# Optimization experiments

Hardware: AMD Instinct MI355X
Metric: run time of the kernel (lower is better)

Reference implementation:

```python
"""Hybrid YOCO-style decoder trunk: RG-LRU layers (self-decoder) followed by forgetting-attention layers (cross-decoder).

Inputs:  x (BATCH, SEQ, D_MODEL) float32 residual stream, mem (BATCH, 256, D_MODEL) float32 memory tokens, plus weights.
Output:  (BATCH, SEQ, D_MODEL).
Layers 0..N_A-1 (mixer A): RMSNorm -> one combined projection [lru-x | lru-gate | mem-query] -> causal conv4 + RG-LRU (gelu gated)
  in parallel with 4-head memory cross-attention -> concat -> one output projection -> residual; RMSNorm -> PEER -> residual.
After the last A layer (including its PEER): one shared K / V / forget-gate projection of the stream (QK-normed keys,
  cumulative log forget gates), reused by every B layer.
Layers N_A..DEPTH-1 (mixer B): RMSNorm -> one combined projection [fox-query | mem-query] -> causal forgetting attention
  against the shared K/V in 128-query blocks, in parallel with memory cross-attention -> concat -> one output projection
  -> residual; RMSNorm -> PEER -> residual.
"""
import jax, jax.numpy as jnp
from jax import lax

D_MODEL = 2048
BATCH = 4
SEQ = 4096
DEPTH = 2

HEAD_DIM = 128
MIX_WIDTH = D_MODEL
MEM_WIDTH = D_MODEL // 4
N_MEM_HEADS = MEM_WIDTH // HEAD_DIM
N_MEM = 256
LRU_WIDTH = MIX_WIDTH - MEM_WIDTH
N_LRU_BLOCKS = LRU_WIDTH // HEAD_DIM
FOX_WIDTH = MIX_WIDTH - MEM_WIDTH
N_FOX_HEADS = FOX_WIDTH // HEAD_DIM
CONV_WIDTH = 4
LRU_C = 8.0
BLOCK_Q = 128
PEER_HEADS = 8
N_KEYS = 128
N_EXPERTS = N_KEYS * N_KEYS
PEER_TOPK = 16
D_QUERY = 256
PEER_HALF = D_QUERY // 2
PEER_CHUNK = 128
N_A_LAYERS = (DEPTH + 1) // 2
N_B_LAYERS = DEPTH // 2
RMS_EPS = 1e-6


def rmsnorm(x, g):
    xf = x.astype(jnp.float32)
    y = xf * lax.rsqrt(jnp.mean(xf * xf, axis=-1, keepdims=True) + RMS_EPS)
    return (y * g.astype(jnp.float32)).astype(x.dtype)


def causal_conv(x, w, b):
    c = x.shape[-1]
    y = lax.conv_general_dilated(x, w[:, None, :], window_strides=(1,), padding=((CONV_WIDTH - 1, 0),),
                                 dimension_numbers=('NWC', 'WIO', 'NWC'), feature_group_count=c)
    return y + b


def rg_lru(x, gate_w, gate_b, lam):
    b_, s_, c_ = x.shape
    xb = x.reshape(b_, s_, N_LRU_BLOCKS, HEAD_DIM)
    gates = (jnp.einsum('bsnc,ncg->bsng', xb, gate_w) + gate_b).astype(jnp.float32)
    r = jax.nn.sigmoid(gates[..., :HEAD_DIM]).reshape(b_, s_, c_)
    i = jax.nn.sigmoid(gates[..., HEAD_DIM:]).reshape(b_, s_, c_)
    log_a = -LRU_C * r * jax.nn.softplus(-lam.astype(jnp.float32))
    a = jnp.exp(log_a)
    u = jnp.sqrt(-jnp.expm1(2.0 * log_a)) * (i * x.astype(jnp.float32))

    def combine(left, right):
        a1, b1 = left
        a2, b2 = right
        return a1 * a2, a2 * b1 + b2

    _, h = lax.associative_scan(combine, (a, u), axis=1)
    return h.astype(x.dtype)


def mem_attention(qm, mem_n, w_kv, q_g, k_g):
    b_, s_, _ = qm.shape
    kv = mem_n @ w_kv
    k = rmsnorm(kv[..., :MEM_WIDTH].reshape(b_, N_MEM, N_MEM_HEADS, HEAD_DIM), k_g)
    v = kv[..., MEM_WIDTH:].reshape(b_, N_MEM, N_MEM_HEADS, HEAD_DIM)
    q = rmsnorm(qm.reshape(b_, s_, N_MEM_HEADS, HEAD_DIM), q_g)
    s = jnp.einsum('bshd,bmhd->bhsm', q, k).astype(jnp.float32) * (HEAD_DIM ** -0.5)
    p = jax.nn.softmax(s, axis=-1)
    o = jnp.einsum('bhsm,bmhd->bshd', p.astype(v.dtype), v)
    return o.reshape(b_, s_, MEM_WIDTH)


def shared_kv(x, norm_g, w_kvf, b_f, k_g):
    b_, s_, _ = x.shape
    z = rmsnorm(x, norm_g) @ w_kvf
    k = rmsnorm(z[..., :FOX_WIDTH].reshape(b_, s_, N_FOX_HEADS, HEAD_DIM), k_g)
    v = z[..., FOX_WIDTH:2 * FOX_WIDTH].reshape(b_, s_, N_FOX_HEADS, HEAD_DIM)
    log_f = jax.nn.log_sigmoid((z[..., 2 * FOX_WIDTH:] + b_f).astype(jnp.float32))
    c = jnp.cumsum(log_f, axis=1).transpose(0, 2, 1)
    return k, v, c


def forgetting_attention(q, k, v, c):
    b_, s_, h_, d_ = q.shape
    n_blocks = s_ // BLOCK_Q
    qb = q.reshape(b_, n_blocks, BLOCK_Q, h_, d_).transpose(1, 0, 2, 3, 4)
    cb = c.reshape(b_, h_, n_blocks, BLOCK_Q).transpose(2, 0, 1, 3)
    key_pos = jnp.arange(s_)

    def one_block(args):
        qi, ci, blk = args
        s = jnp.einsum('bqhd,bkhd->bhqk', qi, k).astype(jnp.float32) * (HEAD_DIM ** -0.5)
        s = s + ci[..., :, None] - c[:, :, None, :]
        q_pos = blk * BLOCK_Q + jnp.arange(BLOCK_Q)
        mask = key_pos[None, :] <= q_pos[:, None]
        s = jnp.where(mask, s, -jnp.inf)
        p = jax.nn.softmax(s, axis=-1)
        return jnp.einsum('bhqk,bkhd->bqhd', p.astype(v.dtype), v)

    out = lax.map(one_block, (qb, cb, jnp.arange(n_blocks)))
    return out.transpose(1, 0, 2, 3, 4).reshape(b_, s_, h_ * d_)


def peer(h, w_q, subkeys, u, v):
    b_, s_, d_ = h.shape
    t_ = b_ * s_
    hf = h.reshape(t_, d_)
    q = (hf @ w_q).reshape(t_, PEER_HEADS, 2, PEER_HALF)
    scores = jnp.einsum('thpc,hpkc->thpk', q, subkeys).astype(jnp.float32)
    top_s, top_i = lax.top_k(scores, PEER_TOPK)
    cand_s = top_s[:, :, 0, :, None] + top_s[:, :, 1, None, :]
    cand_i = top_i[:, :, 0, :, None] * N_KEYS + top_i[:, :, 1, None, :]
    best_s, best_j = lax.top_k(cand_s.reshape(t_, PEER_HEADS, PEER_TOPK * PEER_TOPK), PEER_TOPK)
    idx = jnp.take_along_axis(cand_i.reshape(t_, PEER_HEADS, PEER_TOPK * PEER_TOPK), best_j, axis=-1)
    g = jax.nn.softmax(best_s, axis=-1).astype(h.dtype)
    n_sel = PEER_HEADS * PEER_TOPK
    n_chunks = t_ // PEER_CHUNK

    def one_chunk(args):
        xc, ic, gc = args
        act = jax.nn.gelu(jnp.einsum('ced,cd->ce', u[ic], xc))
        return jnp.einsum('ce,ced->cd', gc * act, v[ic])

    out = lax.map(one_chunk, (hf.reshape(n_chunks, PEER_CHUNK, d_),
                              idx.reshape(n_chunks, PEER_CHUNK, n_sel),
                              g.reshape(n_chunks, PEER_CHUNK, n_sel)))
    return out.reshape(b_, s_, d_)


def setup_inputs(seed: int = 0) -> dict:
    key = jax.random.key(seed)
    ks = jax.random.split(key, 32)
    f32 = jnp.float32
    nrm = lambda k, shape, scale: jax.random.normal(k, shape, f32) * scale
    gain = lambda k, shape: 1.0 + 0.02 * jax.random.normal(k, shape, f32)
    a0 = jax.random.uniform(ks[8], (N_A_LAYERS, LRU_WIDTH), f32, 0.9, 0.999) ** (1.0 / LRU_C)
    return {
        "x": nrm(ks[0], (BATCH, SEQ, D_MODEL), 1.0),
        "mem": nrm(ks[1], (BATCH, N_MEM, D_MODEL), 1.0),
        "a_norm_g": gain(ks[2], (N_A_LAYERS, D_MODEL)),
        "a_w_in": nrm(ks[3], (N_A_LAYERS, D_MODEL, 2 * LRU_WIDTH + MEM_WIDTH), D_MODEL ** -0.5),
        "a_conv_w": nrm(ks[4], (N_A_LAYERS, CONV_WIDTH, LRU_WIDTH), CONV_WIDTH ** -0.5),
        "a_conv_b": nrm(ks[5], (N_A_LAYERS, LRU_WIDTH), 0.02),
        "a_gate_w": nrm(ks[6], (N_A_LAYERS, N_LRU_BLOCKS, HEAD_DIM, 2 * HEAD_DIM), HEAD_DIM ** -0.5),
        "a_gate_b": nrm(ks[7], (N_A_LAYERS, N_LRU_BLOCKS, 2 * HEAD_DIM), 0.02),
        "a_lambda": jnp.log(a0) - jnp.log1p(-a0),
        "a_w_out": nrm(ks[9], (N_A_LAYERS, MIX_WIDTH, D_MODEL), MIX_WIDTH ** -0.5),
        "s_norm_g": gain(ks[10], (D_MODEL,)),
        "s_w_kvf": nrm(ks[11], (D_MODEL, 2 * FOX_WIDTH + N_FOX_HEADS), D_MODEL ** -0.5),
        "s_b_f": 2.0 + 0.5 * jax.random.normal(ks[12], (N_FOX_HEADS,), f32),
        "s_k_norm_g": gain(ks[13], (HEAD_DIM,)),
        "b_norm_g": gain(ks[14], (N_B_LAYERS, D_MODEL)),
        "b_w_in": nrm(ks[15], (N_B_LAYERS, D_MODEL, FOX_WIDTH + MEM_WIDTH), D_MODEL ** -0.5),
        "b_q_norm_g": gain(ks[16], (N_B_LAYERS, HEAD_DIM)),
        "b_w_out": nrm(ks[17], (N_B_LAYERS, MIX_WIDTH, D_MODEL), MIX_WIDTH ** -0.5),
        "m_norm_g": gain(ks[18], (DEPTH, D_MODEL)),
        "m_w_kv": nrm(ks[19], (DEPTH, D_MODEL, 2 * MEM_WIDTH), D_MODEL ** -0.5),
        "m_q_norm_g": gain(ks[20], (DEPTH, HEAD_DIM)),
        "m_k_norm_g": gain(ks[21], (DEPTH, HEAD_DIM)),
        "p_norm_g": gain(ks[22], (DEPTH, D_MODEL)),
        "p_w_q": nrm(ks[23], (DEPTH, D_MODEL, PEER_HEADS * D_QUERY), D_MODEL ** -0.5),
        "p_subkeys": nrm(ks[24], (DEPTH, PEER_HEADS, 2, N_KEYS, PEER_HALF), PEER_HALF ** -0.5),
        "p_u": nrm(ks[25], (DEPTH, N_EXPERTS, D_MODEL), D_MODEL ** -0.5),
        "p_v": nrm(ks[26], (DEPTH, N_EXPERTS, D_MODEL), (PEER_HEADS * PEER_TOPK) ** -0.5),
    }


def reference(x, mem, a_norm_g, a_w_in, a_conv_w, a_conv_b, a_gate_w, a_gate_b, a_lambda, a_w_out,
              s_norm_g, s_w_kvf, s_b_f, s_k_norm_g, b_norm_g, b_w_in, b_q_norm_g, b_w_out,
              m_norm_g, m_w_kv, m_q_norm_g, m_k_norm_g, p_norm_g, p_w_q, p_subkeys, p_u, p_v):
    b_, s_, _ = x.shape
    k_sh = v_sh = c_sh = None
    for layer in range(DEPTH):
        mem_n = rmsnorm(mem, m_norm_g[layer])
        if layer < N_A_LAYERS:
            i = layer
            z = rmsnorm(x, a_norm_g[i]) @ a_w_in[i]
            xb = causal_conv(z[..., :LRU_WIDTH], a_conv_w[i], a_conv_b[i])
            yb = z[..., LRU_WIDTH:2 * LRU_WIDTH]
            qm = z[..., 2 * LRU_WIDTH:]
            main = rg_lru(xb, a_gate_w[i], a_gate_b[i], a_lambda[i]) * jax.nn.gelu(yb)
            w_out = a_w_out[i]
        else:
            if layer == N_A_LAYERS:
                k_sh, v_sh, c_sh = shared_kv(x, s_norm_g, s_w_kvf, s_b_f, s_k_norm_g)
            j = layer - N_A_LAYERS
            z = rmsnorm(x, b_norm_g[j]) @ b_w_in[j]
            q = rmsnorm(z[..., :FOX_WIDTH].reshape(b_, s_, N_FOX_HEADS, HEAD_DIM), b_q_norm_g[j])
            qm = z[..., FOX_WIDTH:]
            main = forgetting_attention(q, k_sh, v_sh, c_sh)
            w_out = b_w_out[j]
        mo = mem_attention(qm, mem_n, m_w_kv[layer], m_q_norm_g[layer], m_k_norm_g[layer])
        x = x + jnp.concatenate([main, mo], axis=-1) @ w_out
        x = x + peer(rmsnorm(x, p_norm_g[layer]), p_w_q[layer], p_subkeys[layer], p_u[layer], p_v[layer])
    return x
```

## Files before the change

### kernel.hip

```cpp
#include <hip/hip_runtime.h>
#include <hip/hip_cooperative_groups.h>
#include <cstdio>
#include <cstdint>
namespace cg = cooperative_groups;

#define LAS __attribute__((address_space(3)))
#define GAS __attribute__((address_space(1)))
typedef unsigned short bf16_t;
typedef short bf16x8 __attribute__((ext_vector_type(8)));
typedef short s16x4 __attribute__((ext_vector_type(4)));
typedef float f32x4 __attribute__((ext_vector_type(4)));
typedef float f32x2 __attribute__((ext_vector_type(2)));
typedef float f32x16 __attribute__((ext_vector_type(16)));
typedef unsigned u32x4 __attribute__((ext_vector_type(4)));
typedef unsigned u32x2 __attribute__((ext_vector_type(2)));
typedef _Float16 h2 __attribute__((ext_vector_type(2)));

constexpr int NB = 4, SEQ = 4096, T = NB * SEQ, DM = 2048, LRU = 1536, MEMW = 512, NMEM = 256, NH = 12, HD = 128;
constexpr int NIN0 = 3584, NL1 = 5120, NEXP = 16384, NMROW = NB * NMEM;
constexpr float EPS = 1e-6f;
constexpr int NTHREADS = 512, NWAVES = 8;

constexpr size_t MiB = 1u << 20;
constexpr size_t O_CTL = 0;
constexpr size_t O_WIN0 = 1 * MiB;
constexpr size_t O_WOUT0 = O_WIN0 + 14 * MiB;
constexpr size_t O_WL1 = O_WOUT0 + 8 * MiB;
constexpr size_t O_WOUT1 = O_WL1 + 20 * MiB;
constexpr size_t O_WQ0 = O_WOUT1 + 8 * MiB;
constexpr size_t O_WQ1 = O_WQ0 + 8 * MiB;
constexpr size_t O_WMKV = O_WQ1 + 8 * MiB;
constexpr size_t O_WGATE = O_WMKV + 8 * MiB;
constexpr size_t O_SUBK = O_WGATE + 1 * MiB;
constexpr size_t O_WF = O_SUBK + 1 * MiB;
constexpr size_t O_SMALL = O_WF + 1 * MiB;
constexpr size_t O_RS1 = O_SMALL;
constexpr size_t O_LOGF = O_SMALL + 64 * 1024;
constexpr size_t O_CC = O_LOGF + 768 * 1024;
constexpr size_t O_GG = O_CC + 768 * 1024;
constexpr size_t O_SPL = O_GG + 4096;
constexpr size_t O_TSC = O_SPL + 8192;
constexpr size_t O_ROWSS = O_SMALL + 2 * MiB;
constexpr size_t O_RSP = O_ROWSS + 2 * MiB;
constexpr size_t O_QMSS = O_RSP;
constexpr size_t O_MKSS = O_QMSS + 1 * MiB;
constexpr size_t O_SSL1 = O_MKSS + 1 * MiB;
constexpr size_t O_CARRY = O_SSL1 + 7 * MiB;
constexpr size_t O_MEMN = O_CARRY + 3 * MiB;
constexpr size_t O_MKV = O_MEMN + 8 * MiB;
constexpr size_t O_IDX = O_MKV + 20 * MiB;
constexpr size_t O_GW = O_IDX + 8 * MiB;
constexpr size_t O_TAB = O_GW + 8 * MiB;
constexpr size_t TAB_NIB = (size_t)8 * 16384 * 128, TAB_ONE = TAB_NIB + (size_t)16384 * 16 + 786432;
constexpr size_t O_XS16 = O_TAB + 128 * MiB;
constexpr size_t O_CAT = O_XS16 + 64 * MiB;
constexpr size_t O_ZX = O_CAT + 64 * MiB;
constexpr size_t O_X8 = O_ZX;
constexpr size_t O_GY = O_ZX + 48 * MiB;
constexpr size_t O_LOGFP = O_GY + 48 * MiB;
constexpr size_t O_QM = O_LOGFP;
constexpr size_t O_XC = O_QM + 16 * MiB;
constexpr size_t O_X4 = O_XC;
constexpr size_t O_SX = O_XC + 32 * MiB;
constexpr size_t O_AA = O_XC + 48 * MiB;
constexpr size_t O_PART = O_AA;
constexpr size_t O_UU = O_AA + 96 * MiB;
constexpr size_t O_W8 = O_UU;
constexpr size_t O_Q16 = O_UU + 96 * MiB;
constexpr size_t O_ZL1 = O_Q16 + 64 * MiB;
constexpr size_t WS_END = O_ZL1 + 160 * MiB;
static_assert(WS_END <= 1024 * MiB, "workspace map");

__device__ __forceinline__ unsigned cvtpk(float lo, float hi) { unsigned r; asm volatile("v_cvt_pk_bf16_f32 %0, %1, %2" : "=v"(r) : "v"(lo), "v"(hi)); return r; }
__device__ __forceinline__ float bf_lo(unsigned w) { return __uint_as_float(w << 16); }
__device__ __forceinline__ float bf_hi(unsigned w) { return __uint_as_float(w & 0xffff0000u); }
__device__ __forceinline__ float fast_exp(float x) { return __builtin_amdgcn_exp2f(x * 1.4426950408889634f); }
__device__ __forceinline__ float log1p_pos(float y) { const float ser = y * (1.f - y * (0.5f - y * (0.33333334f - 0.25f * y))); const float lg = __builtin_amdgcn_logf(1.f + y) * 0.6931471805599453f; return y < 0.03f ? ser : lg; }
__device__ __forceinline__ float one_minus_exp(float x) { const float ser = -x * (1.f + x * (0.5f + x * (0.16666667f + x * 0.041666668f))); const float big = 1.f - fast_exp(x); return x > -0.03f ? ser : big; }
__device__ __forceinline__ float sigmoidf_(float x) { return __builtin_amdgcn_rcpf(1.f + fast_exp(-x)); }
__device__ __forceinline__ float gelu_tanh(float x) { const float u = x * (1.f + 0.044715f * x * x); return x * __builtin_amdgcn_rcpf(1.f + __builtin_amdgcn_exp2f(u * (-2.f * 0.7978845608028654f * 1.4426950408889634f))); }
template <int CTRL> __device__ __forceinline__ float dppf(float v) { return __int_as_float(__builtin_amdgcn_update_dpp(0, __float_as_int(v), CTRL, 0xF, 0xF, true)); }
__device__ __forceinline__ float xsum16(float v) { auto r = __builtin_amdgcn_permlane16_swap(__float_as_uint(v), __float_as_uint(v), false, false); return __uint_as_float(r[0]) + __uint_as_float(r[1]); }
__device__ __forceinline__ float xsum32(float v) { auto r = __builtin_amdgcn_permlane32_swap(__float_as_uint(v), __float_as_uint(v), false, false); return __uint_as_float(r[0]) + __uint_as_float(r[1]); }
__device__ __forceinline__ float xmax16(float v) { auto r = __builtin_amdgcn_permlane16_swap(__float_as_uint(v), __float_as_uint(v), false, false); return fmaxf(__uint_as_float(r[0]), __uint_as_float(r[1])); }
__device__ __forceinline__ float xmax32(float v) { auto r = __builtin_amdgcn_permlane32_swap(__float_as_uint(v), __float_as_uint(v), false, false); return fmaxf(__uint_as_float(r[0]), __uint_as_float(r[1])); }
__device__ __forceinline__ float wave_sum(float v) {
    v += dppf<0xB1>(v); v += dppf<0x4E>(v); v += dppf<0x141>(v); v += dppf<0x140>(v);
    v = xsum16(v); v = xsum32(v); return v;
}
__device__ __forceinline__ float wave_max(float v) {
    v = fmaxf(v, dppf<0xB1>(v)); v = fmaxf(v, dppf<0x4E>(v)); v = fmaxf(v, dppf<0x141>(v)); v = fmaxf(v, dppf<0x140>(v));
    v = xmax16(v); v = xmax32(v); return v;
}

namespace pg8 {
constexpr int BM = 256, BK = 64, HALF = 128, HTB = HALF * BK * 2, STAGE_BYTES = 8 * HTB, NXCD = 8, WGM = 8;
__host__ __device__ __forceinline__ int lds_byte(int r, int c) { const int st = (r >> 4) * 2 + (c >> 5), rr = r & 15, cc = c & 31, ob = rr * 64 + cc * 2; return st * 1024 + (ob ^ (((ob >> 9) & 1) << 5)); }
__host__ __device__ __forceinline__ void stage_rc(int b, int& R, int& C) { const int st = b / 1024, sb = b % 1024, swz = sb ^ (((sb >> 9) & 1) << 5); R = (st >> 1) * 16 + swz / 64; C = (st & 1) * 32 + (swz % 64) / 2; }
__host__ __device__ __forceinline__ int perm32(int rho) { const int n = rho >> 4, i = rho & 15; return 8 * (i >> 2) + 4 * n + (i & 3); }

struct Unit { int pm, pn; };
struct Gemm { const GAS bf16_t* A; const GAS bf16_t* Bt; int M, N, K, lda, ldb, acol; };

struct StaticOrder {
    int nM, nN, nwg, G, c;
    __device__ void init(int M, int N, int G_, int c_) { nM = M / BM; nN = N / BM; nwg = nM * nN; G = G_; c = c_; }
    __device__ bool next(int i, Unit& u) const {
        const long L = (long)i * G + c; if (L >= nwg) return false;
        int wgid = (int)L; { const int q = nwg / NXCD, r = nwg % NXCD, xcd = wgid % NXCD, off = wgid / NXCD; wgid = (xcd < r ? xcd * (q + 1) : r * (q + 1) + (xcd - r) * q) + off; }
        const int nig = WGM * nN, gid = wgid / nig, fm = gid * WGM, gsz = (nM - fm) < WGM ? (nM - fm) : WGM;
        u.pm = fm + ((wgid % nig) % gsz); u.pn = (wgid % nig) / gsz; return true;
    }
};

typedef int v8i_t __attribute__((ext_vector_type(8)));
typedef int v4i_t __attribute__((ext_vector_type(4)));
template <class Epi, bool FP8>
__device__ __forceinline__ void gemm_phase(LAS unsigned char* lds, const Gemm g, const StaticOrder& S, const Epi& E, const int tid) {
    const int wid = __builtin_amdgcn_readfirstlane(tid >> 6), lane = tid & 63, wr = wid >> 2, wc = wid & 3, fr = lane & 15, fq = lane >> 4;
    const int K = g.K, nt = K / BK;
    unsigned voffA[2], voffB[2];
#pragma unroll
    for (int i = 0; i < 2; ++i) { int R, C; stage_rc(tid * 16 + i * 8192, R, C); const int Rb = (R & ~31) + perm32(R & 31);
        voffA[i] = (unsigned)(R * g.lda + C) * 2u; voffB[i] = (unsigned)(Rb * g.ldb + C) * 2u; }
    const size_t kstep = (size_t)(BK * 2);
    const size_t hstepA = (size_t)HALF * g.lda * 2, hstepB = (size_t)HALF * g.ldb * 2;
    const size_t tstepA = 2 * hstepA, tstepB = 2 * hstepB;
    const unsigned ldsw = (unsigned)wid * 1024u;
    const int aoff = lds_byte(wr * 64 + fr, fq * 8), boff = lds_byte(wc * 32 + fr, fq * 8);
#define PG8_SA(b, h) (((b) * 2 + (h)) * HTB)
#define PG8_SB(b, h) ((4 + (b) * 2 + (h)) * HTB)
#define PG8_STAGE(bufoff, gbase, voff) do { _Pragma("unroll") for (int _i = 0; _i < 2; ++_i) \
        __builtin_amdgcn_global_load_lds((const GAS unsigned*)((gbase) + (voff)[_i]), (LAS unsigned*)(lds + (bufoff) + ldsw + _i * 8192), 16, 0, 0); } while (0)
#define PG8_LD2(dst, off_) do { const u32x4 lo_ = *(const LAS u32x4*)(lds + (off_)), hi_ = *(const LAS u32x4*)(lds + (off_) + 1024); \
        dst = (v8i_t){(int)lo_.x, (int)lo_.y, (int)lo_.z, (int)lo_.w, (int)hi_.x, (int)hi_.y, (int)hi_.z, (int)hi_.w}; } while (0)
#define PG8_LDA(dst, b, h) do { _Pragma("unroll") for (int m = 0; m < 4; ++m) PG8_LD2(dst[m], PG8_SA(b, h) + aoff + m * 2048); } while (0)
#define PG8_LDB(dst, b, h) do { _Pragma("unroll") for (int n = 0; n < 2; ++n) PG8_LD2(dst[n], PG8_SB(b, h) + boff + n * 2048); } while (0)
#define PG8_HALF(v, k) ((k) ? __builtin_shufflevector(v, v, 4, 5, 6, 7) : __builtin_shufflevector(v, v, 0, 1, 2, 3))
#define PG8_MMA(ai, bj, At, Bt) do { __builtin_amdgcn_s_setprio(1); _Pragma("unroll") for (int m = 0; m < 4; ++m) _Pragma("unroll") for (int n = 0; n < 2; ++n) { \
        if constexpr (FP8) asm volatile("v_mfma_scale_f32_16x16x128_f8f6f4 %0, %1, %2, %0, %3, %4 op_sel_hi:[0,0,0]" : "+v"(acc[ai][bj][m][n]) : "v"(Bt[n]), "v"(At[m]), "v"(sc_w), "v"(sc_x));     \
        else { _Pragma("unroll") for (int k = 0; k < 2; ++k) { const v4i_t bh_ = PG8_HALF(Bt[n], k), ah_ = PG8_HALF(At[m], k); \
                acc[ai][bj][m][n] = __builtin_amdgcn_mfma_f32_16x16x32_bf16(__builtin_bit_cast(bf16x8, bh_), __builtin_bit_cast(bf16x8, ah_), acc[ai][bj][m][n], 0, 0, 0); } } } \
        __builtin_amdgcn_s_setprio(0); } while (0)
#define PG8_WAIT_V(n) asm volatile("s_waitcnt vmcnt(" #n ")" ::: "memory")
#define PG8_WAIT_L(n) asm volatile("s_waitcnt lgkmcnt(" #n ")" ::: "memory")
#define PG8_BAR __builtin_amdgcn_s_barrier()
#define PG8_SCHED __builtin_amdgcn_sched_barrier(0)
    Unit cur, nxt; int ui = 0;
    if (!S.next(0, cur)) return;
    f32x4 acc[2][2][4][2];
#pragma unroll
    for (int a = 0; a < 2; ++a)
#pragma unroll
        for (int b = 0; b < 2; ++b)
#pragma unroll
            for (int m = 0; m < 4; ++m)
#pragma unroll
                for (int n = 0; n < 2; ++n) acc[a][b][m][n] = (f32x4){0.f, 0.f, 0.f, 0.f};
    v8i_t At[4], B0[2], B1[2];
    const int sc_w = 121, sc_x = 127;
    const GAS char* cA = (const GAS char*)g.A + (size_t)cur.pm * tstepA + (size_t)cur.pn * g.acol * 2; const GAS char* cB = (const GAS char*)g.Bt + (size_t)cur.pn * tstepB;
    PG8_STAGE(PG8_SB(0, 0), cB, voffB); PG8_STAGE(PG8_SB(0, 1), cB + hstepB, voffB); PG8_STAGE(PG8_SA(0, 0), cA, voffA); PG8_STAGE(PG8_SA(0, 1), cA + hstepA, voffA);
    if (wr == 1) PG8_BAR;
    PG8_WAIT_V(2); PG8_BAR;
    PG8_STAGE(PG8_SB(1, 0), cB + kstep, voffB); PG8_STAGE(PG8_SA(1, 0), cA + kstep, voffA); PG8_STAGE(PG8_SB(1, 1), cB + hstepB + kstep, voffB);
    PG8_WAIT_V(6); PG8_BAR;
    for (;;) {
        const bool has_next = S.next(ui + 1, nxt);
        const GAS char* nA = has_next ? (const GAS char*)g.A + (size_t)nxt.pm * tstepA + (size_t)nxt.pn * g.acol * 2 : cA; const GAS char* nB = has_next ? (const GAS char*)g.Bt + (size_t)nxt.pn * tstepB : cB;
        for (int t = 0; t < nt; t += 2) {
            const bool last = (t == nt - 2);
            const GAS char* a1 = cA + (size_t)(t + 1) * kstep;
            const GAS char* a2 = last ? nA : cA + (size_t)(t + 2) * kstep; const GAS char* b2 = last ? nB : cB + (size_t)(t + 2) * kstep;
            const GAS char* a3 = a2 + kstep; const GAS char* b3 = b2 + kstep;
            PG8_LDB(B0, 0, 0); PG8_LDB(B1, 0, 1); PG8_SCHED; PG8_LDA(At, 0, 0); PG8_STAGE(PG8_SA(1, 1), a1 + hstepA, voffA);
            PG8_WAIT_V(8); PG8_WAIT_L(0); PG8_BAR; PG8_MMA(0, 0, At, B0); PG8_MMA(0, 1, At, B1); PG8_BAR; PG8_SCHED;
            PG8_LDA(At, 0, 1); PG8_STAGE(PG8_SB(0, 0), b2, voffB); PG8_STAGE(PG8_SB(0, 1), b2 + hstepB, voffB); PG8_STAGE(PG8_SA(0, 0), a2, voffA);
            PG8_WAIT_V(8); PG8_WAIT_L(0); PG8_BAR; PG8_MMA(1, 0, At, B0); PG8_MMA(1, 1, At, B1); PG8_BAR; PG8_SCHED;
            PG8_LDB(B0, 1, 0); PG8_LDB(B1, 1, 1); PG8_SCHED; PG8_LDA(At, 1, 0); PG8_STAGE(PG8_SA(0, 1), a2 + hstepA, voffA);
            PG8_WAIT_V(8); PG8_WAIT_L(0); PG8_BAR; PG8_MMA(0, 0, At, B0); PG8_MMA(0, 1, At, B1); PG8_BAR; PG8_SCHED;
            PG8_LDA(At, 1, 1); PG8_STAGE(PG8_SB(1, 0), b3, voffB); PG8_STAGE(PG8_SB(1, 1), b3 + hstepB, voffB); PG8_STAGE(PG8_SA(1, 0), a3, voffA);
            PG8_WAIT_V(8); PG8_WAIT_L(0); PG8_BAR; PG8_MMA(1, 0, At, B0); PG8_MMA(1, 1, At, B1); PG8_BAR; PG8_SCHED;
        }
        if (wr == 0) PG8_BAR;
        { int ln_; asm volatile("v_mbcnt_lo_u32_b32 %0, -1, 0\n\tv_mbcnt_hi_u32_b32 %0, -1, %0" : "=v"(ln_));
          E(acc, cur, wr, wc, ln_ & 15, ln_ >> 4); }
        if (!has_next) break;
#pragma unroll
        for (int a = 0; a < 2; ++a)
#pragma unroll
            for (int b = 0; b < 2; ++b)
#pragma unroll
                for (int m = 0; m < 4; ++m)
#pragma unroll
                    for (int n = 0; n < 2; ++n) acc[a][b][m][n] = (f32x4){0.f, 0.f, 0.f, 0.f};
        cur = nxt; cA = nA; cB = nB; ++ui;
        if (wr == 1) PG8_BAR;
    }
    PG8_WAIT_V(0);
    PG8_BAR;
#undef PG8_SA
#undef PG8_SB
#undef PG8_STAGE
#undef PG8_LDA
#undef PG8_LDB
#undef PG8_LD2
#undef PG8_HALF
#undef PG8_MMA
#undef PG8_WAIT_V
#undef PG8_WAIT_L
#undef PG8_BAR
#undef PG8_SCHED
}
}

enum { EM_IN0 = 0, EM_MKV = 1, EM_GATE = 2, EM_RES = 3, EM_PQ = 4, EM_L1 = 5 };
struct Epi {
    int mode;
    GAS unsigned char* ws;
    const GAS float* resid;
    GAS float* outf;
    GAS bf16_t* o16;
    GAS float* ssq;
    const GAS float* gate_b;
    typedef pg8::Unit Unit;
    __device__ __forceinline__ static void st8(GAS bf16_t* p, f32x4 v0, f32x4 v1) {
        u32x4 w; w.x = cvtpk(v0[0], v0[1]); w.y = cvtpk(v0[2], v0[3]); w.z = cvtpk(v1[0], v1[1]); w.w = cvtpk(v1[2], v1[3]); *(GAS u32x4*)p = w; }
    __device__ __forceinline__ static float sq8(f32x4 a, f32x4 b) { return (a[0] * a[0] + a[1] * a[1]) + (a[2] * a[2] + a[3] * a[3]) + (b[0] * b[0] + b[1] * b[1]) + (b[2] * b[2] + b[3] * b[3]); }
    __device__ __forceinline__ void operator()(f32x4 (&acc)[2][2][4][2], const Unit& u, int wr, int wc, int fr, int fq) const {
        const int row0 = u.pm * 256 + wr * 64 + fr;
        const int cin = wc * 32 + 8 * fq;
        if (mode == EM_IN0) {
            GAS bf16_t* base; int ld, colt; int kind;
            if (u.pn < 6) { base = (GAS bf16_t*)(ws + O_ZX); ld = LRU; colt = u.pn * 256; kind = 0; }
            else if (u.pn < 12) { base = (GAS bf16_t*)(ws + O_GY); ld = LRU; colt = (u.pn - 6) * 256; kind = 1; }
            else { base = (GAS bf16_t*)(ws + O_ZL1); ld = NL1; colt = 4608 + (u.pn - 12) * 256; kind = 2; }
            GAS float* qmss = (GAS float*)(ws + O_SSL1);
#pragma unroll
            for (int ai = 0; ai < 2; ++ai)
#pragma unroll
                for (int m = 0; m < 4; ++m) { const int row = row0 + ai * 128 + m * 16;
#pragma unroll
                    for (int bj = 0; bj < 2; ++bj) { f32x4 v0 = acc[ai][bj][m][0], v1 = acc[ai][bj][m][1];
                        if (kind == 1) {
#pragma unroll
                            for (int j = 0; j < 4; ++j) { v0[j] = gelu_tanh(v0[j]); v1[j] = gelu_tanh(v1[j]); } }
                        st8(base + (size_t)row * ld + colt + bj * 128 + cin, v0, v1);
                        if (kind == 2) { float s = sq8(v0, v1); s = xsum16(s); s = xsum32(s);
                            if (fq == 0) qmss[(size_t)row * 112 + (24 + (u.pn - 12) * 2 + bj) * 4 + wc] = s; } } }
        } else if (mode == EM_MKV) {
#pragma unroll
            for (int ai = 0; ai < 2; ++ai)
#pragma unroll
                for (int m = 0; m < 4; ++m) { const int row = row0 + ai * 128 + m * 16;
#pragma unroll
                    for (int bj = 0; bj < 2; ++bj) { const f32x4 v0 = acc[ai][bj][m][0], v1 = acc[ai][bj][m][1];
                        st8(o16 + (size_t)row * NL1 + u.pn * 256 + bj * 128 + cin, v0, v1);
                        if (u.pn < 2) { float s = sq8(v0, v1); s = xsum16(s); s = xsum32(s);
                            if (fq == 0) ssq[(size_t)row * 112 + (u.pn * 2 + bj) * 4 + wc] = s; } } }
        } else if (mode == EM_GATE) {
            const int ch = u.pn * 128 + cin;
            const GAS bf16_t* xc = (const GAS bf16_t*)(ws + O_XC); GAS _Float16* LA = (GAS _Float16*)(ws + O_AA); GAS _Float16* UH = (GAS _Float16*)(ws + O_UU);
            const GAS float* spl = (const GAS float*)(ws + O_SPL) + ch; const GAS float* gb = gate_b + u.pn * 256 + cin;
#pragma unroll
            for (int n = 0; n < 2; ++n) {
                const f32x4 sp = *(const GAS f32x4*)(spl + 4 * n), br = *(const GAS f32x4*)(gb + 4 * n), bi = *(const GAS f32x4*)(gb + 128 + 4 * n);
#pragma unroll
                for (int ai = 0; ai < 2; ++ai)
#pragma unroll
                    for (int m = 0; m < 4; ++m) { const int row = row0 + ai * 128 + m * 16;
                        const u32x2 xw = *(const GAS u32x2*)(xc + (size_t)row * LRU + ch + 4 * n);
                        const f32x4 xv = {bf_lo(xw.x), bf_hi(xw.x), bf_lo(xw.y), bf_hi(xw.y)};
                        float lav[4], uvv[4];
#pragma unroll
                        for (int j = 0; j < 4; ++j) { const float r = sigmoidf_(acc[ai][0][m][n][j] + br[j]), ig = sigmoidf_(acc[ai][1][m][n][j] + bi[j]);
                            const float la = -8.f * r * sp[j];
                            lav[j] = la; uvv[j] = __builtin_amdgcn_sqrtf(one_minus_exp(2.f * la)) * (ig * xv[j]); }
                        { const h2 l0 = {(_Float16)lav[0], (_Float16)lav[1]}, l1 = {(_Float16)lav[2], (_Float16)lav[3]}, u0 = {(_Float16)uvv[0], (_Float16)uvv[1]}, u1 = {(_Float16)uvv[2], (_Float16)uvv[3]};
                          *(GAS u32x2*)(LA + (size_t)row * LRU + ch + 4 * n) = (u32x2){__builtin_bit_cast(unsigned, l0), __builtin_bit_cast(unsigned, l1)};
                          *(GAS u32x2*)(UH + (size_t)row * LRU + ch + 4 * n) = (u32x2){__builtin_bit_cast(unsigned, u0), __builtin_bit_cast(unsigned, u1)}; } }
            }
        } else if (mode == EM_RES) {
            GAS bf16_t* xs = (GAS bf16_t*)(ws + O_XS16); GAS float* rowss = (GAS float*)(ws + O_ROWSS);
#pragma unroll
            for (int ai = 0; ai < 2; ++ai)
#pragma unroll
                for (int m = 0; m < 4; ++m) { const int row = row0 + ai * 128 + m * 16; float s = 0.f;
#pragma unroll
                    for (int bj = 0; bj < 2; ++bj) { const size_t off = (size_t)row * DM + u.pn * 256 + bj * 128 + cin;
                        f32x4 r0, r1;
                        if (resid) { r0 = *(const GAS f32x4*)(resid + off); r1 = *(const GAS f32x4*)(resid + off + 4); }
                        else { const u32x4 w = *(const GAS u32x4*)(xs + off); r0 = (f32x4){bf_lo(w.x), bf_hi(w.x), bf_lo(w.y), bf_hi(w.y)}; r1 = (f32x4){bf_lo(w.z), bf_hi(w.z), bf_lo(w.w), bf_hi(w.w)}; }
                        const f32x4 v0 = acc[ai][bj][m][0] + r0, v1 = acc[ai][bj][m][1] + r1;
                        st8(xs + off, v0, v1); s += sq8(v0, v1); }
                    s = xsum16(s); s = xsum32(s);
                    if (fq == 0) rowss[(size_t)row * 32 + u.pn * 4 + wc] = s; }
        } else if (mode == EM_PQ) {
            const GAS float* rowss = (const GAS float*)(ws + O_ROWSS);
#pragma unroll
            for (int ai = 0; ai < 2; ++ai)
#pragma unroll
                for (int m = 0; m < 4; ++m) { const int row = row0 + ai * 128 + m * 16;
                    const f32x4 p0 = *(const GAS f32x4*)(rowss + (size_t)row * 32 + fq * 8), p1 = *(const GAS f32x4*)(rowss + (size_t)row * 32 + fq * 8 + 4);
                    float s = (p0[0] + p0[1]) + (p0[2] + p0[3]) + (p1[0] + p1[1]) + (p1[2] + p1[3]); s = xsum16(s); s = xsum32(s);
                    const float r = rsqrtf(s * (1.f / DM) + EPS);
#pragma unroll
                    for (int bj = 0; bj < 2; ++bj) st8(o16 + (size_t)row * DM + u.pn * 256 + bj * 128 + cin, acc[ai][bj][m][0] * r, acc[ai][bj][m][1] * r); }
        } else {
            const GAS float* rsp = (const GAS float*)(ws + O_RSP); GAS bf16_t* zl1 = (GAS bf16_t*)(ws + O_ZL1); GAS float* ssl1 = (GAS float*)(ws + O_SSL1);
            const int slot0 = u.pn < 6 ? u.pn * 2 : (u.pn >= 12 ? 12 + (u.pn - 12) * 2 : -1);
#pragma unroll
            for (int ai = 0; ai < 2; ++ai)
#pragma unroll
                for (int m = 0; m < 4; ++m) { const int row = row0 + ai * 128 + m * 16;
                    const f32x4 q0 = *(const GAS f32x4*)(rsp + (size_t)row * 8), q1 = *(const GAS f32x4*)(rsp + (size_t)row * 8 + 4);
                    const float r = rsqrtf(((q0[0] + q0[1]) + (q0[2] + q0[3]) + (q1[0] + q1[1]) + (q1[2] + q1[3])) * (1.f / DM) + EPS);
#pragma unroll
                    for (int bj = 0; bj < 2; ++bj) { const f32x4 v0 = acc[ai][bj][m][0] * r, v1 = acc[ai][bj][m][1] * r;
                        st8(zl1 + (size_t)row * NL1 + u.pn * 256 + bj * 128 + cin, v0, v1);
                        if (slot0 >= 0) { float s = sq8(v0, v1); s = xsum16(s); s = xsum32(s);
                            if (fq == 0) ssl1[(size_t)row * 112 + (slot0 + bj) * 4 + wc] = s; } } }
        }
    }
};

namespace att {
constexpr float SCALE = 0.08838834764831845f;
constexpr int NW = 8, QBLK = 32, KVBLK = 64, QB = NW * QBLK, D = 128;
constexpr int SHM_V = KVBLK * D * 2, SHM_K = KVBLK * D * 2;
constexpr int OFF_WS = 2 * SHM_V + 2 * SHM_K;
constexpr int OFF_KS = OFF_WS + 2048;
constexpr int OFF_BS = OFF_KS + 16384;
constexpr int LDS_END = OFF_BS + 16384;
constexpr int WBIG = 1 << 28;

#define KSWZ(row, colB) ((row) * 256 + ((colB) ^ (((row) & 7) << 4)))
#define SBAR() __builtin_amdgcn_sched_barrier(0)
__device__ __forceinline__ int v_st(int k, int c) { const int kk = (k & ~0xC) | ((k & 4) << 1) | ((k & 8) >> 1); return ((kk >> 3) * 4 + (c >> 5)) * 512 + ((kk & 7) * 32 + (c & 31)) * 2; }
__device__ __forceinline__ int v_rd_base(int lane) { return ((lane & 3) << 3) | (((lane >> 2) & 3) << 6) | (((lane >> 4) & 1) << 5) | (((lane >> 5) & 1) << 8); }
constexpr int v_rd_off(int d0, int ks, int half) { return d0 * 512 + ks * 4096 + half * 2048; }
__device__ __forceinline__ int crow(int r, int hi) { return (r & 3) + 8 * (r >> 2) + 4 * hi; }
__device__ __forceinline__ bf16x8 load8(const GAS bf16_t* p) { return *(const GAS bf16x8*)p; }
__device__ __forceinline__ bf16x8 scale8(bf16x8 v, float s) { const u32x4 w = *reinterpret_cast<u32x4*>(&v); u32x4 o;
    o.x = cvtpk(bf_lo(w.x) * s, bf_hi(w.x) * s); o.y = cvtpk(bf_lo(w.y) * s, bf_hi(w.y) * s); o.z = cvtpk(bf_lo(w.z) * s, bf_hi(w.z) * s); o.w = cvtpk(bf_lo(w.w) * s, bf_hi(w.w) * s);
    return *reinterpret_cast<bf16x8*>(&o); }
__device__ __forceinline__ void mask_tile(f32x16& p0, f32x16& p1, int dq, unsigned W) {
    const float NEG = -__builtin_inff();
#pragma unroll
    for (int r = 0; r < 16; ++r) {
        const int c = (r & 3) + 8 * (r >> 2);
        if ((unsigned)(dq - c) >= W) p0[r] = NEG;
        if ((unsigned)(dq - c - 32) >= W) p1[r] = NEG;
    }
}
constexpr float THR = 8.f;
__device__ __forceinline__ void partialSM(f32x16& p0, f32x16& p1, float& m_reg, float& mn, float& alpha) {
    float pmax = p0[0]; for (int r = 1; r < 16; ++r) pmax = fmaxf(pmax, p0[r]); for (int r = 0; r < 16; ++r) pmax = fmaxf(pmax, p1[r]);
    { auto rr = __builtin_amdgcn_permlane32_swap(__float_as_uint(pmax), __float_as_uint(pmax), false, false);
      pmax = fmaxf(__uint_as_float(rr[0]), __uint_as_float(rr[1])); }
    constexpr float C2 = 1.4426950408889634f * SCALE;
    if (__builtin_expect(__all((pmax - m_reg) * SCALE <= THR), 1)) { mn = m_reg; alpha = 1.f; }
    else { mn = fmaxf(m_reg, pmax); alpha = __builtin_amdgcn_exp2f((m_reg - mn) * C2); m_reg = mn; }
    const float mnL = -mn * C2;
    for (int r = 0; r < 16; ++r) p0[r] = fmaf(p0[r], C2, mnL); for (int r = 0; r < 16; ++r) p1[r] = fmaf(p1[r], C2, mnL);
    for (int r = 0; r < 16; ++r) p0[r] = __builtin_amdgcn_exp2f(p0[r]);
}
__device__ __forceinline__ void finishSM(f32x16& p0, f32x16& p1, float alpha, float& l_reg, bf16x8& pa0, bf16x8& pa1, bf16x8& pa2, bf16x8& pa3) {
    for (int r = 0; r < 16; ++r) p1[r] = __builtin_amdgcn_exp2f(p1[r]);
    float ps = 0; for (int r = 0; r < 16; ++r) ps += p0[r]; for (int r = 0; r < 16; ++r) ps += p1[r];
    { auto rr = __builtin_amdgcn_permlane32_swap(__float_as_uint(ps), __float_as_uint(ps), false, false);
      ps = __uint_as_float(rr[0]) + __uint_as_float(rr[1]); }
    l_reg = l_reg * alpha + ps;
#define PK4(P, B_, OUT) do { unsigned a0 = cvtpk(P[B_+0], P[B_+1]), a1 = cvtpk(P[B_+2], P[B_+3]);                          \
        unsigned b0 = cvtpk(P[B_+4], P[B_+5]), b1 = cvtpk(P[B_+6], P[B_+7]);                                             \
        auto r0 = __builtin_amdgcn_permlane32_swap(a0, b0, false, false); auto r1 = __builtin_amdgcn_permlane32_swap(a1, b1, false, false); \
        u32x4 w = {r0[0], r1[0], r0[1], r1[1]}; OUT = *reinterpret_cast<bf16x8*>(&w); } while (0)
    PK4(p0, 0, pa0); PK4(p0, 8, pa1); PK4(p1, 0, pa2); PK4(p1, 8, pa3);
#undef PK4
}
template <int KB>
__device__ __forceinline__ void qkt(f32x16& p0, f32x16& p1, const char* K_lds, int r32, int hi, const bf16x8* qr, const float* bp  ) {
    { const f32x4 a = *(const f32x4*)(bp), b = *(const f32x4*)(bp + 8), c = *(const f32x4*)(bp + 16), d = *(const f32x4*)(bp + 24);
      p0 = (f32x16){a[0], a[1], a[2], a[3], b[0], b[1], b[2], b[3], c[0], c[1], c[2], c[3], d[0], d[1], d[2], d[3]}; }
    { const f32x4 a = *(const f32x4*)(bp + 32), b = *(const f32x4*)(bp + 40), c = *(const f32x4*)(bp + 48), d = *(const f32x4*)(bp + 56);
      p1 = (f32x16){a[0], a[1], a[2], a[3], b[0], b[1], b[2], b[3], c[0], c[1], c[2], c[3], d[0], d[1], d[2], d[3]}; }
    const char* kb[4];
#pragma unroll
    for (int dd = 0; dd < 4; ++dd) kb[dd] = K_lds + KB * SHM_K + KSWZ(r32, (dd * 16 + hi * 8) * 2);
#pragma unroll
    for (int d0 = 0; d0 < 8; ++d0) { const char* a = kb[d0 & 3] + (d0 >> 2) * 128;
        bf16x8 b0 = *reinterpret_cast<const bf16x8*>(a);
        bf16x8 b1 = *reinterpret_cast<const bf16x8*>(a + 32 * 256);
        p0 = __builtin_amdgcn_mfma_f32_32x32x16_bf16(b0, qr[d0], p0, 0, 0, 0);
        p1 = __builtin_amdgcn_mfma_f32_32x32x16_bf16(b1, qr[d0], p1, 0, 0, 0); }
}
template <int KB>
__device__ __forceinline__ void qkt0(f32x16& p0, f32x16& p1, const char* K_lds, int r32, int hi, const bf16x8* qr) {
    p0 = f32x16{}; p1 = f32x16{};
    const char* kb[4];
#pragma unroll
    for (int dd = 0; dd < 4; ++dd) kb[dd] = K_lds + KB * SHM_K + KSWZ(r32, (dd * 16 + hi * 8) * 2);
#pragma unroll
    for (int d0 = 0; d0 < 8; ++d0) { const char* a = kb[d0 & 3] + (d0 >> 2) * 128;
        bf16x8 b0 = *reinterpret_cast<const bf16x8*>(a);
        bf16x8 b1 = *reinterpret_cast<const bf16x8*>(a + 32 * 256);
        p0 = __builtin_amdgcn_mfma_f32_32x32x16_bf16(b0, qr[d0], p0, 0, 0, 0);
        p1 = __builtin_amdgcn_mfma_f32_32x32x16_bf16(b1, qr[d0], p1, 0, 0, 0); }
}
template <int VB>
__device__ __forceinline__ void pv_tile(f32x16* o, int vb0, bf16x8 pa0, bf16x8 pa1, bf16x8 pa2, bf16x8 pa3) {
#define TRRD(dst, off) asm volatile("ds_read_b64_tr_b16 %0, %1 offset:%2" : "=&v"(dst) : "v"(vb0), "i"(off) : "memory")
#define PV_D0(d0) do { s16x4 l0, l1, l2, l3, h0, h1, h2_, h3; constexpr int b_ = VB * SHM_V + v_rd_off(d0, 0, 0); \
        TRRD(l0, b_); TRRD(h0, b_ + 2048); TRRD(l1, b_ + 4096); TRRD(h1, b_ + 6144); TRRD(l2, b_ + 8192); TRRD(h2_, b_ + 10240); TRRD(l3, b_ + 12288); TRRD(h3, b_ + 14336); \
        asm volatile("s_waitcnt lgkmcnt(0)" ::: "memory"); SBAR();   \
        o[d0] = __builtin_amdgcn_mfma_f32_32x32x16_bf16(pa0, (bf16x8){l0[0], l0[1], l0[2], l0[3], h0[0], h0[1], h0[2], h0[3]}, o[d0], 0, 0, 0);   \
        o[d0] = __builtin_amdgcn_mfma_f32_32x32x16_bf16(pa1, (bf16x8){l1[0], l1[1], l1[2], l1[3], h1[0], h1[1], h1[2], h1[3]}, o[d0], 0, 0, 0);   \
        o[d0] = __builtin_amdgcn_mfma_f32_32x32x16_bf16(pa2, (bf16x8){l2[0], l2[1], l2[2], l2[3], h2_[0], h2_[1], h2_[2], h2_[3]}, o[d0], 0, 0, 0);   \
        o[d0] = __builtin_amdgcn_mfma_f32_32x32x16_bf16(pa3, (bf16x8){l3[0], l3[1], l3[2], l3[3], h3[0], h3[1], h3[2], h3[3]}, o[d0], 0, 0, 0); } while (0)
    PV_D0(0); PV_D0(1); PV_D0(2); PV_D0(3);
#undef PV_D0
#undef TRRD
}

struct BlockRef { const GAS bf16_t* Q; const GAS bf16_t* K; const GAS bf16_t* V; GAS bf16_t* O; const GAS float* qss; const GAS float* kss; const GAS float* cc; const GAS float* gg;
                  int P0, skv; };
constexpr int LDQ = 5120, LDK = 5120, LDO = 2048, LDSS = 112;
struct Seam { bf16x8 qr[8]; bf16x8 st_v0, st_v1, st_k0, st_k1; int jlo; };
#define ROWK(p, k0, rr) ((p) + (size_t)((k0) + (rr)) * LDK + sc)
#define VMW() asm volatile("s_waitcnt vmcnt(0)" ::: "memory")
#define VMWN(n) asm volatile("s_waitcnt vmcnt(%0)" :: "i"(n) : "memory")
#define SLOAD_H(Kp, Vp, k0) do { S.st_v0 = load8(ROWK(Vp, k0, sr)); S.st_v1 = load8(ROWK(Vp, k0, 32 + sr));              \
                         S.st_k0 = load8(ROWK(Kp, k0, sr)); S.st_k1 = load8(ROWK(Kp, k0, 32 + sr)); } while (0)
#define SWRITE_HK(bf, k0) do { *(bf16x8*)(K_lds + (bf) * SHM_K + kws) = scale8(S.st_k0, ksr[(k0)]); *(bf16x8*)(K_lds + (bf) * SHM_K + kws + 32 * 256) = scale8(S.st_k1, ksr[(k0) + 32]); } while (0)
#define SWRITE_HV(bf) do { *(bf16x8*)(V_lds + (bf) * SHM_V + vst0) = S.st_v0; *(bf16x8*)(V_lds + (bf) * SHM_V + vst1) = S.st_v1; } while (0)
#define SWRITE_H(bf, k0) do { SWRITE_HV(bf); SWRITE_HK(bf, k0); } while (0)

__device__ __forceinline__ void attn_prime(const BlockRef& cur, char* lds, Seam& S, const int tid) {
    const int wid = __builtin_amdgcn_readfirstlane(tid >> 6), lane = tid & 63, r32 = lane & 31, hi = lane >> 5;
    const int sr = tid >> 4, sc = (tid & 15) * 8, kws = KSWZ(sr, sc * 2); char* K_lds = lds + 2 * SHM_V;
    float* ks_l = (float*)(lds + OFF_KS); float* bs_l = (float*)(lds + OFF_BS); const float* ksr = ks_l + sr;
    int j_hi = (cur.P0 + QB - 1) / KVBLK + 1; if (j_hi > cur.skv / KVBLK) j_hi = cur.skv / KVBLK;
    const int nkeys = j_hi * KVBLK;
    const float c0 = cur.cc ? cur.cc[cur.P0] : 0.f;
    int jlo = 0;
    if (cur.cc) { const float thr = cur.gg[128]; const int jd = cur.P0 / KVBLK;
        const float cv = lane <= jd ? cur.cc[lane * KVBLK + KVBLK - 1] : 0.f;
        const bool keep = lane > jd || (c0 - cv > -thr);
        jlo = __ffsll((long long)__ballot(keep)) - 1; }
    S.jlo = jlo;
    for (int s = jlo * KVBLK + tid; s < nkeys; s += NTHREADS) {
        const f32x4 p = *(const GAS f32x4*)(cur.kss + (size_t)s * LDSS);
        ks_l[s] = rsqrtf(((p[0] + p[1]) + (p[2] + p[3])) * (1.f / 128.f) + EPS);
        bs_l[s] = cur.cc ? (c0 - cur.cc[s]) * (1.f / SCALE) : 0.f;
    }
    __syncthreads();
    const int qrow = wid * QBLK + r32;
    const f32x4 qp = *(const GAS f32x4*)(cur.qss + (size_t)qrow * LDSS);
    const float rq = rsqrtf(((qp[0] + qp[1]) + (qp[2] + qp[3])) * (1.f / 128.f) + EPS);
#pragma unroll
    for (int d0 = 0; d0 < 8; ++d0) {
        const u32x4 w = *(const GAS u32x4*)(cur.Q + (size_t)qrow * LDQ + d0 * 16 + hi * 8);
        const f32x4 g0 = *(const GAS f32x4*)(cur.gg + d0 * 16 + hi * 8), g1 = *(const GAS f32x4*)(cur.gg + d0 * 16 + hi * 8 + 4);
        u32x4 o; o.x = cvtpk(bf_lo(w.x) * rq * g0[0], bf_hi(w.x) * rq * g0[1]); o.y = cvtpk(bf_lo(w.y) * rq * g0[2], bf_hi(w.y) * rq * g0[3]);
        o.z = cvtpk(bf_lo(w.z) * rq * g1[0], bf_hi(w.z) * rq * g1[1]); o.w = cvtpk(bf_lo(w.w) * rq * g1[2], bf_hi(w.w) * rq * g1[3]);
        S.qr[d0] = *reinterpret_cast<bf16x8*>(&o);
    }
    SLOAD_H(cur.K, cur.V, jlo * KVBLK); VMW(); SWRITE_HK(0, jlo * KVBLK);
    __syncthreads();
}
__device__ __forceinline__ void attn_block(const BlockRef& cur, char* lds, Seam& S, const int tid) {
    const int wid = __builtin_amdgcn_readfirstlane(tid >> 6), lane = tid & 63, r32 = lane & 31, hi = lane >> 5;
    const int W = WBIG;
    int j_hi = (cur.P0 + QB - 1) / KVBLK + 1; if (j_hi > cur.skv / KVBLK) j_hi = cur.skv / KVBLK;
    const int j_lo = S.jlo; const int NT = j_hi - j_lo;
    const int qlo = cur.P0 - j_lo * KVBLK + wid * QBLK, qm = qlo + r32 - 4 * hi;
    char* V_lds = lds; char* K_lds = lds + 2 * SHM_V;
    float* ws = (float*)(lds + OFF_WS) + wid * 64; float* li_l = ws, * al_l = ws + 32;
    const float* bs_l = (const float*)(lds + OFF_BS) + j_lo * KVBLK + 4 * hi;
    float m_reg = -1e30f, l_reg = 0; f32x16 o[4] = {};
    const int sr = tid >> 4, sc = (tid & 15) * 8, vst0 = v_st(sr, sc), vst1 = v_st(32 + sr, sc), kws = KSWZ(sr, sc * 2);
    const float* ksr = (const float*)(lds + OFF_KS) + j_lo * KVBLK + sr;
    const int vb0 = (int)(uintptr_t)V_lds + v_rd_base(lane);
    const GAS bf16_t* Kh = cur.K + (size_t)j_lo * KVBLK * LDK; const GAS bf16_t* Vh = cur.V + (size_t)j_lo * KVBLK * LDK;
#define RESC(a) do { if (__any((a) < 1.f)) { if (hi == 0) al_l[r32] = (a); asm volatile("s_waitcnt lgkmcnt(0)" ::: "memory");              \
                     for (int d_ = 0; d_ < 4; ++d_) for (int r = 0; r < 16; ++r) o[d_][r] *= al_l[crow(r, hi)]; } } while (0)
#define KBASE(t) ((t) * KVBLK)
#define MASKT(P0_, P1_, t) do { const int kb_ = KBASE(t); if (kb_ + KVBLK - 1 > qlo) mask_tile(P0_, P1_, qm - kb_, (unsigned)W); } while (0)
    f32x16 pA0, pA1, pB0, pB1; float mnA, mnB, alA, alB; bf16x8 pa0, pa1, pa2, pa3;
    SWRITE_HV(0); SBAR();
    if (NT > 1) { SLOAD_H(Kh, Vh, KBASE(1)); }
    SBAR(); qkt<0>(pA0, pA1, K_lds, r32, hi, S.qr, bs_l + KBASE(0));
    MASKT(pA0, pA1, 0); partialSM(pA0, pA1, m_reg, mnA, alA);
    if (NT > 1) { VMW(); SWRITE_H(1, KBASE(1)); }
    __syncthreads();
#define HALF_STEP(PX0, PX1, mnX, alX, PY0, PY1, alY, t, KB, VB, SB) do {                                                      \
        SBAR(); qkt<KB>(PX0, PX1, K_lds, r32, hi, S.qr, bs_l + KBASE(t));                                                         \
        finishSM(PY0, PY1, alY, l_reg, pa0, pa1, pa2, pa3); SBAR();                                                           \
        if ((t) + 1 < NT) { SLOAD_H(Kh, Vh, KBASE((t) + 1)); SBAR(); }                                               \
        pv_tile<VB>(o, vb0, pa0, pa1, pa2, pa3); MASKT(PX0, PX1, (t)); partialSM(PX0, PX1, m_reg, mnX, alX);                                        \
        __syncthreads();                                                                                                      \
        if ((t) + 1 < NT) { VMW(); SWRITE_H(SB, KBASE((t) + 1)); }                                                                          \
        RESC(alX); __syncthreads(); } while (0)
    for (int t = 1; t + 1 < NT; t += 2) {
        HALF_STEP(pB0, pB1, mnB, alB, pA0, pA1, alA, t, 1, 0, 0);
        HALF_STEP(pA0, pA1, mnA, alA, pB0, pB1, alB, t + 1, 0, 1, 1);
    }
    const bool even = (NT & 1) == 0;
    if (even) { SBAR(); qkt<1>(pB0, pB1, K_lds, r32, hi, S.qr, bs_l + KBASE(NT - 1)); SBAR(); }
    finishSM(pA0, pA1, alA, l_reg, pa0, pa1, pa2, pa3); SBAR();
    pv_tile<0>(o, vb0, pa0, pa1, pa2, pa3);
    if (even) { MASKT(pB0, pB1, NT - 1); partialSM(pB0, pB1, m_reg, mnB, alB); __syncthreads(); RESC(alB);
        finishSM(pB0, pB1, alB, l_reg, pa0, pa1, pa2, pa3); SBAR(); pv_tile<1>(o, vb0, pa0, pa1, pa2, pa3); }
    SBAR();
    if (hi == 0) li_l[r32] = l_reg; asm volatile("s_waitcnt lgkmcnt(0)" ::: "memory");
    float rli[16];
#pragma unroll
    for (int r = 0; r < 16; ++r) rli[r] = __builtin_amdgcn_rcpf(li_l[crow(r, hi)]);
    GAS bf16_t* Ow = cur.O + (size_t)(wid * QBLK) * LDO;
#pragma unroll
    for (int r = 0; r < 16; ++r) { const int orow = crow(r, hi);
#pragma unroll
        for (int d0 = 0; d0 < 4; ++d0) { const float v = o[d0][r] * rli[r];
            const float vn = dppf<0xB1>(v);
            if ((r32 & 1) == 0) *(GAS unsigned*)(Ow + (size_t)orow * LDO + d0 * 32 + r32) = cvtpk(v, vn); } }
    __syncthreads();
#undef RESC
#undef KBASE
#undef MASKT
#undef HALF_STEP
}
constexpr int MOFF_K = 4 * SHM_V, MOFF_WS = MOFF_K + 4 * SHM_K, MOFF_KS = MOFF_WS + 2048;
__device__ __forceinline__ void mem_attn_unit(const BlockRef& cur, char* lds, const int tid) {
    const int wid = __builtin_amdgcn_readfirstlane(tid >> 6), lane = tid & 63, r32 = lane & 31, hi = lane >> 5;
    const int sr = tid >> 4, sc = (tid & 15) * 8, kws = KSWZ(sr, sc * 2), vst0 = v_st(sr, sc), vst1 = v_st(32 + sr, sc);
    char* V_lds = lds; char* K_lds = lds + MOFF_K; float* ks_l = (float*)(lds + MOFF_KS);
    float* ws = (float*)(lds + MOFF_WS) + wid * 64; float* li_l = ws, * al_l = ws + 32;
    float ksv = 0.f;
    if (tid < 256) { const f32x4 p = *(const GAS f32x4*)(cur.kss + (size_t)tid * LDSS); ksv = rsqrtf(((p[0] + p[1]) + (p[2] + p[3])) * (1.f / 128.f) + EPS); }
    bf16x8 kk[4][2], vv[4][2];
#pragma unroll
    for (int t = 0; t < 4; ++t) { kk[t][0] = load8(ROWK(cur.K, t * KVBLK, sr)); kk[t][1] = load8(ROWK(cur.K, t * KVBLK, 32 + sr)); vv[t][0] = load8(ROWK(cur.V, t * KVBLK, sr)); vv[t][1] = load8(ROWK(cur.V, t * KVBLK, 32 + sr)); }
    const int qrow = wid * QBLK + r32;
    const f32x4 qp = *(const GAS f32x4*)(cur.qss + (size_t)qrow * LDSS);
    u32x4 qw[8];
#pragma unroll
    for (int d0 = 0; d0 < 8; ++d0) qw[d0] = *(const GAS u32x4*)(cur.Q + (size_t)qrow * LDQ + d0 * 16 + hi * 8);
    if (tid < 256) ks_l[tid] = ksv;
    __syncthreads();
#pragma unroll
    for (int t = 0; t < 4; ++t) { *(bf16x8*)(K_lds + t * SHM_K + kws) = scale8(kk[t][0], ks_l[t * KVBLK + sr]); *(bf16x8*)(K_lds + t * SHM_K + kws + 32 * 256) = scale8(kk[t][1], ks_l[t * KVBLK + 32 + sr]);
        *(bf16x8*)(V_lds + t * SHM_V + vst0) = vv[t][0]; *(bf16x8*)(V_lds + t * SHM_V + vst1) = vv[t][1]; }
    const float rq = rsqrtf(((qp[0] + qp[1]) + (qp[2] + qp[3])) * (1.f / 128.f) + EPS);
    bf16x8 qr[8];
#pragma unroll
    for (int d0 = 0; d0 < 8; ++d0) { const u32x4 w = qw[d0];
        const f32x4 g0 = *(const GAS f32x4*)(cur.gg + d0 * 16 + hi * 8), g1 = *(const GAS f32x4*)(cur.gg + d0 * 16 + hi * 8 + 4);
        u32x4 o; o.x = cvtpk(bf_lo(w.x) * rq * g0[0], bf_hi(w.x) * rq * g0[1]); o.y = cvtpk(bf_lo(w.y) * rq * g0[2], bf_hi(w.y) * rq * g0[3]);
        o.z = cvtpk(bf_lo(w.z) * rq * g1[0], bf_hi(w.z) * rq * g1[1]); o.w = cvtpk(bf_lo(w.w) * rq * g1[2], bf_hi(w.w) * rq * g1[3]);
        qr[d0] = *reinterpret_cast<bf16x8*>(&o); }
    __syncthreads();
    const int vb0 = (int)(uintptr_t)V_lds + v_rd_base(lane);
    float m_reg = -1e30f, l_reg = 0; f32x16 o[4] = {};
#define MEM_TILE(t) do { f32x16 p0, p1; float mn, al; bf16x8 pa0, pa1, pa2, pa3; \
        qkt0<t>(p0, p1, K_lds, r32, hi, qr); partialSM(p0, p1, m_reg, mn, al); \
        if (__any(al < 1.f)) { if (hi == 0) al_l[r32] = al; asm volatile("s_waitcnt lgkmcnt(0)" ::: "memory"); for (int d_ = 0; d_ < 4; ++d_) for (int r = 0; r < 16; ++r) o[d_][r] *= al_l[crow(r, hi)]; } \
        finishSM(p0, p1, al, l_reg, pa0, pa1, pa2, pa3); SBAR(); pv_tile<t>(o, vb0, pa0, pa1, pa2, pa3); SBAR(); } while (0)
    MEM_TILE(0); MEM_TILE(1); MEM_TILE(2); MEM_TILE(3);
#undef MEM_TILE
    if (hi == 0) li_l[r32] = l_reg; asm volatile("s_waitcnt lgkmcnt(0)" ::: "memory");
    float rli[16];
#pragma unroll
    for (int r = 0; r < 16; ++r) rli[r] = __builtin_amdgcn_rcpf(li_l[crow(r, hi)]);
    GAS bf16_t* Ow = cur.O + (size_t)(wid * QBLK) * LDO;
#pragma unroll
    for (int r = 0; r < 16; ++r) { const int orow = crow(r, hi);
#pragma unroll
        for (int d0 = 0; d0 < 4; ++d0) { const float v = o[d0][r] * rli[r];
            const float vn = dppf<0xB1>(v);
            if ((r32 & 1) == 0) *(GAS unsigned*)(Ow + (size_t)orow * LDO + d0 * 32 + r32) = cvtpk(v, vn); } }
    __syncthreads();
}
#undef ROWK
#undef VMW
#undef VMWN
#undef SLOAD_H
#undef SWRITE_HK
#undef SWRITE_HV
#undef SWRITE_H
#undef KSWZ
#undef SBAR
}


struct Frame {
    GAS unsigned char* ws; const float* const* in_; GAS float* out;
    __device__ __forceinline__ const GAS float* in(int i) const { return (const GAS float*)in_[i]; }
    int tid, lane, wave, gw, ngw, gtid, ngt;
};
enum { I_X = 0, I_MEM, I_ANORM, I_AWIN, I_ACONVW, I_ACONVB, I_AGATEW, I_AGATEB, I_ALAMBDA, I_AWOUT, I_SNORM, I_SWKVF, I_SBF, I_SKNORM, I_BNORM, I_BWIN, I_BQNORM, I_BWOUT,
       I_MNORM, I_MWKV, I_MQNORM, I_MKNORM, I_PNORM, I_PWQ, I_PSUBK, I_PU, I_PV, N_IN };

struct TrItem { const GAS float* W; const GAS float* gain; GAS bf16_t* WT; int ldw, ldt, row_off, k0, n0; };
__device__ __forceinline__ void tr_load(const TrItem& d, float (&wv)[32], int lane) {
#pragma unroll
    for (int i = 0; i < 32; ++i) wv[i] = __builtin_nontemporal_load(d.W + (size_t)(d.k0 + 2 * i + (lane >> 5)) * d.ldw + d.n0 + (lane & 31));
}
__device__ __forceinline__ void tr_proc(const TrItem& d, float (&wv)[32], LAS float* scr, int lane) {
    if (d.gain) {
#pragma unroll
        for (int i = 0; i < 32; ++i) wv[i] *= d.gain[d.k0 + 2 * i + (lane >> 5)]; }
#pragma unroll
    for (int i = 0; i < 32; ++i) scr[(2 * i + (lane >> 5)) * 33 + (lane & 31)] = wv[i];
    asm volatile("s_waitcnt lgkmcnt(0)" ::: "memory");
    const int c = lane & 7;
#pragma unroll
    for (int j = 0; j < 4; ++j) { const int n = (lane >> 3) + 8 * j; const LAS float* s = scr + (8 * c) * 33 + n;
        u32x4 o; o.x = cvtpk(s[0 * 33], s[1 * 33]); o.y = cvtpk(s[2 * 33], s[3 * 33]); o.z = cvtpk(s[4 * 33], s[5 * 33]); o.w = cvtpk(s[6 * 33], s[7 * 33]);
        *(GAS u32x4*)(d.WT + (size_t)(d.row_off + d.n0 + n) * d.ldt + d.k0 + 8 * c) = o; }
    asm volatile("s_waitcnt lgkmcnt(0)" ::: "memory");
}
__device__ __forceinline__ void transpose_item_fp8(const GAS float* W, int ldw, const GAS float* gain, GAS unsigned char* WT, int ldt, LAS float* scr, int nblk, int item, int lane) {
    const int kb = item / nblk, nb = item % nblk, k0 = 64 * kb, n0 = 32 * nb;
    float wv[32];
#pragma unroll
    for (int i = 0; i < 32; ++i) wv[i] = W[(size_t)(k0 + 2 * i + (lane >> 5)) * ldw + n0 + (lane & 31)];
#pragma unroll
    for (int i = 0; i < 32; ++i) wv[i] *= gain[k0 + 2 * i + (lane >> 5)] * 64.f;
#pragma unroll
    for (int i = 0; i < 32; ++i) scr[(2 * i + (lane >> 5)) * 33 + (lane & 31)] = wv[i];
    asm volatile("s_waitcnt lgkmcnt(0)" ::: "memory");
    const int c = lane & 3;
#pragma unroll
    for (int j = 0; j < 2; ++j) { const int n = (lane >> 2) + 16 * j; const LAS float* sp = scr + (16 * c) * 33 + n; u32x4 o;
#pragma unroll
        for (int w = 0; w < 4; ++w) { int pk = __builtin_amdgcn_cvt_pk_fp8_f32(sp[(4 * w) * 33], sp[(4 * w + 1) * 33], 0, false); pk = __builtin_amdgcn_cvt_pk_fp8_f32(sp[(4 * w + 2) * 33], sp[(4 * w + 3) * 33], pk, true); o[w] = (unsigned)pk; }
        *(GAS u32x4*)(WT + (size_t)(n0 + n) * ldt + k0 + 16 * c) = o; }
    asm volatile("s_waitcnt lgkmcnt(0)" ::: "memory");
}
struct CtRow { f32x4 v[8]; GAS unsigned char* dst; int row, which; };
__device__ __forceinline__ void ct_load(Frame& F, int layer, int it, CtRow& R) {
    R.which = it & 1; R.row = it >> 1;
    const GAS float* src = F.in(R.which ? I_PV : I_PU) + ((size_t)layer * NEXP + R.row) * DM + F.lane * 4;
    R.dst = F.ws + O_TAB + (size_t)(layer * 2 + R.which) * TAB_ONE;
#pragma unroll
    for (int c = 0; c < 8; ++c) R.v[c] = __builtin_nontemporal_load((const GAS f32x4*)(src + c * 256));
}
__device__ __forceinline__ void ct_proc(Frame& F, int layer, CtRow& R, const f32x4 (&gnr)[8]) {
    _Float16 shv = (_Float16)0.f;
#pragma unroll
    for (int c = 0; c < 8; ++c) { f32x4 x = R.v[c]; if (!R.which) x = x * gnr[c];
        float amax = fmaxf(fmaxf(fabsf(x[0]), fabsf(x[1])), fmaxf(fabsf(x[2]), fabsf(x[3])));
        amax = wave_max(amax);
        const _Float16 sh = (_Float16)fmaxf(amax * (1.f / 6.f), 1e-6f);
        const float qs = __builtin_amdgcn_rcpf((float)sh);
        unsigned pk = __builtin_amdgcn_cvt_scalef32_pk_fp4_f32(0u, x[0] * qs, x[1] * qs, 1.0f, 0); pk = __builtin_amdgcn_cvt_scalef32_pk_fp4_f32(pk, x[2] * qs, x[3] * qs, 1.0f, 1);
        *(GAS unsigned short*)(R.dst + ((size_t)c * NEXP + R.row) * 128 + F.lane * 2) = (unsigned short)pk;
        shv = (F.lane == c) ? sh : shv; }
    if (F.lane < 8) *(GAS unsigned short*)(R.dst + TAB_NIB + ((size_t)R.row * 8 + F.lane) * 2) = __builtin_bit_cast(unsigned short, shv);
}
__device__ __forceinline__ void convert_tables(Frame& F, int layer, int ibeg, int iend, int wk, int nwk) {
    if (ibeg + wk >= iend) return;
    const int ilast = ibeg + wk + ((iend - 1 - ibeg - wk) / nwk) * nwk;
    CtRow A, B;
    f32x4 gnr[8];
#pragma unroll
    for (int c = 0; c < 8; ++c) gnr[c] = *(const GAS f32x4*)(F.in(I_PNORM) + layer * DM + F.lane * 4 + c * 256);
    ct_load(F, layer, ibeg + wk, A);
    for (int it = ibeg + wk; it < iend; it += 2 * nwk) {
        ct_load(F, layer, it + nwk <= ilast ? it + nwk : ilast, B);
        ct_proc(F, layer, A, gnr);
        ct_load(F, layer, it + 2 * nwk <= ilast ? it + 2 * nwk : ilast, A);
        if (it + nwk < iend) ct_proc(F, layer, B, gnr);
    }
}
__device__ __forceinline__ void norm_row_bf16(const GAS float* xrow, const GAS float* gain, GAS bf16_t* orow, int lane) {
    f32x4 v[8]; float s = 0.f;
#pragma unroll
    for (int j = 0; j < 8; ++j) { v[j] = *(const GAS f32x4*)(xrow + j * 256 + lane * 4); s += (v[j][0] * v[j][0] + v[j][1] * v[j][1]) + (v[j][2] * v[j][2] + v[j][3] * v[j][3]); }
    const float r = rsqrtf(wave_sum(s) * (1.f / DM) + EPS);
#pragma unroll
    for (int j = 0; j < 8; ++j) { f32x4 g = gain ? *(const GAS f32x4*)(gain + j * 256 + lane * 4) : (f32x4){1.f, 1.f, 1.f, 1.f};
        u32x2 o; o.x = cvtpk(v[j][0] * r * g[0], v[j][1] * r * g[1]); o.y = cvtpk(v[j][2] * r * g[2], v[j][3] * r * g[3]);
        *(GAS u32x2*)(orow + j * 256 + lane * 4) = o; }
}
__device__ __forceinline__ void step_prologue(Frame& F, LAS unsigned char* lds) {
    LAS float* scr = (LAS float*)(lds + F.wave * 16384);
    GAS unsigned char* ws = F.ws;
    constexpr int I0 = 32 * (NIN0 / 32), I1 = 32 * 64, I2 = 32 * 96, I3 = 32 * 64, I4 = 32 * 64, I5 = 32 * 64, I6 = 32 * 64, I7 = 32 * 32, I8 = 32 * 32, I9 = 12 * 16;
    constexpr int NITEMS = I0 + I1 + I2 + I3 + I4 + I5 + I6 + I7 + I8 + I9;
#define TR_DESC(D, it_) do { int r = (it_) < NITEMS ? (it_) : NITEMS - 1; int nblk; \
        if (r < I0) { D = {F.in(I_AWIN), F.in(I_ANORM), (GAS bf16_t*)(ws + O_WIN0), NIN0, DM, 0, 0, 0}; nblk = NIN0 / 32; } else { r -= I0; \
        if (r < I1) { D = {F.in(I_AWOUT), nullptr, (GAS bf16_t*)(ws + O_WOUT0), DM, DM, 0, 0, 0}; nblk = 64; } else { r -= I1; \
        if (r < I2) { D = {F.in(I_SWKVF), F.in(I_SNORM), (GAS bf16_t*)(ws + O_WL1), 3084, DM, 0, 0, 0}; nblk = 96; } else { r -= I2; \
        if (r < I3) { D = {F.in(I_BWIN), F.in(I_BNORM), (GAS bf16_t*)(ws + O_WL1), DM, DM, 3072, 0, 0}; nblk = 64; } else { r -= I3; \
        if (r < I4) { D = {F.in(I_BWOUT), nullptr, (GAS bf16_t*)(ws + O_WOUT1), DM, DM, 0, 0, 0}; nblk = 64; } else { r -= I4; \
        if (r < I5) { D = {F.in(I_PWQ), F.in(I_PNORM), (GAS bf16_t*)(ws + O_WQ0), DM, DM, 0, 0, 0}; nblk = 64; } else { r -= I5; \
        if (r < I6) { D = {F.in(I_PWQ) + (size_t)DM * DM, F.in(I_PNORM) + DM, (GAS bf16_t*)(ws + O_WQ1), DM, DM, 0, 0, 0}; nblk = 64; } else { r -= I6; \
        if (r < I7) { D = {F.in(I_MWKV), nullptr, (GAS bf16_t*)(ws + O_WMKV), 1024, DM, 0, 0, 0}; nblk = 32; } else { r -= I7; \
        if (r < I8) { D = {F.in(I_MWKV) + (size_t)DM * 1024, nullptr, (GAS bf16_t*)(ws + O_WMKV) + (size_t)1024 * DM, 1024, DM, 0, 0, 0}; nblk = 32; } else { r -= I8; \
          const int blk = r / 16; r = r % 16; D = {F.in(I_AGATEW) + (size_t)blk * 128 * 256, nullptr, (GAS bf16_t*)(ws + O_WGATE), 256, 128, blk * 256, 0, 0}; nblk = 8; } } } } } } } } } \
        D.k0 = 64 * (r / nblk); D.n0 = 32 * (r % nblk); } while (0)
    for (int it = F.gw; it < NITEMS; it += F.ngw) { float wv[32]; TrItem d; TR_DESC(d, it); tr_load(d, wv, F.lane); tr_proc(d, wv, scr, F.lane); }
#undef TR_DESC
    { const GAS float* sk = F.in(I_PSUBK); GAS bf16_t* o = (GAS bf16_t*)(ws + O_SUBK);
      for (int i = F.gtid; i < 2 * 16 * 128 * 128 / 2; i += F.ngt) *(GAS unsigned*)(o + 2 * i) = cvtpk(sk[2 * i], sk[2 * i + 1]); }
    { GAS float* wf = (GAS float*)(ws + O_WF); const GAS float* w = F.in(I_SWKVF); const GAS float* g = F.in(I_SNORM);
      for (int i = F.gtid; i < 12 * DM; i += F.ngt) { const int j = i / DM, k = i % DM; wf[i] = w[(size_t)k * 3084 + 3072 + j] * g[k]; } }
    { GAS float* spl = (GAS float*)(ws + O_SPL); const GAS float* lam = F.in(I_ALAMBDA);
      for (int i = F.gtid; i < LRU; i += F.ngt) { const float z = -lam[i]; spl[i] = fmaxf(z, 0.f) + log1p_pos(fast_exp(-fabsf(z))); } }
    if (F.gw == 0) {
        float m = 0.f; for (int d = F.lane; d < 128; d += 64) m = fmaxf(m, fabsf(F.in(I_BQNORM)[d] * F.in(I_SKNORM)[d]));
        m = wave_max(m);
        if (F.lane == 0) ((GAS float*)(ws + O_GG))[512] = 2.f * 11.3137085f * m + 30.f; }
    { GAS float* gg = (GAS float*)(ws + O_GG);
      for (int i = F.gtid; i < 384; i += F.ngt) { const int a = i / 128, d = i % 128;
          gg[a == 0 ? 384 + d : i] = a == 0 ? F.in(I_BQNORM)[d] * F.in(I_SKNORM)[d] : F.in(I_MQNORM)[(a - 1) * 128 + d] * F.in(I_MKNORM)[(a - 1) * 128 + d]; } }
    {
        const GAS float* xin = F.in(I_X) + F.lane * 4; GAS bf16_t* xo = (GAS bf16_t*)(ws + O_XS16) + F.lane * 4;
        const int mlast = F.gw + ((T - 1 - F.gw) / F.ngw) * F.ngw;
#define XN_LOAD(V, m_) do { const int mm_ = (m_) <= mlast ? (m_) : mlast; _Pragma("unroll") for (int j = 0; j < 8; ++j) V[j] = __builtin_nontemporal_load((const GAS f32x4*)(xin + (size_t)mm_ * DM + j * 256)); } while (0)
#define XN_PROC(V, m_) do { if ((m_) < T) { float s0 = 0.f; _Pragma("unroll") for (int j = 0; j < 8; ++j) s0 += (V[j][0] * V[j][0] + V[j][1] * V[j][1]) + (V[j][2] * V[j][2] + V[j][3] * V[j][3]); \
            const float r0 = rsqrtf(wave_sum(s0) * (1.f / DM) + EPS); \
            _Pragma("unroll") for (int j = 0; j < 8; ++j) { u32x2 a; a.x = cvtpk(V[j][0] * r0, V[j][1] * r0); a.y = cvtpk(V[j][2] * r0, V[j][3] * r0); *(GAS u32x2*)(xo + (size_t)(m_) * DM + j * 256) = a; } } } while (0)
        f32x4 va[8], vb[8];
        XN_LOAD(va, F.gw);
        for (int m = F.gw; m < T; m += 2 * F.ngw) { XN_LOAD(vb, m + F.ngw); XN_PROC(va, m); XN_LOAD(va, m + 2 * F.ngw); XN_PROC(vb, m + F.ngw); }
#undef XN_LOAD
#undef XN_PROC
    }
    for (int m = F.gw; m < 2 * NMROW; m += F.ngw) { const int l = m / NMROW, r = m % NMROW;
        norm_row_bf16(F.in(I_MEM) + (size_t)r * DM, F.in(I_MNORM) + l * DM, (GAS bf16_t*)(ws + O_MEMN) + (size_t)m * DM, F.lane); }
    convert_tables(F, 0, 0, 2 * NEXP, F.gw, F.ngw);
}
__device__ __forceinline__ void step_conv(Frame& F) {
    const GAS bf16_t* zx = (const GAS bf16_t*)(F.ws + O_ZX); GAS bf16_t* xc = (GAS bf16_t*)(F.ws + O_XC);
    const GAS float* cw = F.in(I_ACONVW); const GAS float* cb = F.in(I_ACONVB);
    constexpr int RUN = 16, NCG = LRU / 256, NU = (T / RUN) * NCG;
    unsigned lo = (unsigned)F.lane; asm volatile("" : "+v"(lo));
    struct CvU { f32x4 w[4], b; u32x2 r[RUN + 3]; };
#define CV_LOADU(U, u_) do { const int uu_ = (u_) < NU ? (u_) : NU - 1; const int cg_ = uu_ % NCG, t0_ = (uu_ / NCG) * RUN; const unsigned ch_ = cg_ * 256 + lo * 4; \
        _Pragma("unroll") for (int k = 0; k < 4; ++k) U.w[k] = *(const GAS f32x4*)(cw + k * LRU + ch_); U.b = *(const GAS f32x4*)(cb + ch_); \
        const bool first_ = (t0_ & (SEQ - 1)) == 0; \
        _Pragma("unroll") for (int i = 0; i < RUN + 3; ++i) U.r[i] = (i < 3 && first_) ? (u32x2){0u, 0u} : *(const GAS u32x2*)(zx + (size_t)(t0_ - 3 + i) * LRU + ch_); } while (0)
#define CV_PROCU(U, u_) do { if ((u_) < NU) { const int cg_ = (u_) % NCG, t0_ = ((u_) / NCG) * RUN; const unsigned ch_ = cg_ * 256 + lo * 4; \
        _Pragma("unroll") for (int i = 0; i < RUN; ++i) { f32x4 a = U.b; \
            _Pragma("unroll") for (int k = 0; k < 4; ++k) { const u32x2 q = U.r[i + k]; \
                a[0] = fmaf(U.w[k][0], bf_lo(q.x), a[0]); a[1] = fmaf(U.w[k][1], bf_hi(q.x), a[1]); a[2] = fmaf(U.w[k][2], bf_lo(q.y), a[2]); a[3] = fmaf(U.w[k][3], bf_hi(q.y), a[3]); } \
            u32x2 o; o.x = cvtpk(a[0], a[1]); o.y = cvtpk(a[2], a[3]); *(GAS u32x2*)(xc + (size_t)(t0_ + i) * LRU + ch_) = o; } } } while (0)
    CvU A, B;
    CV_LOADU(A, F.gw);
    for (int u = F.gw; u < NU; u += 2 * F.ngw) { CV_LOADU(B, u + F.ngw); CV_PROCU(A, u); CV_LOADU(A, u + 2 * F.ngw); CV_PROCU(B, u + F.ngw); }
#undef CV_LOADU
#undef CV_PROCU
}
constexpr int SCK = 32, NCK = SEQ / SCK;
typedef _Float16 h8_t __attribute__((ext_vector_type(8)));
__device__ __forceinline__ void scan_load(const GAS _Float16* LA, const GAS _Float16* UH, size_t off, float (&a)[8], float (&u)[8]) {
    const h8_t l = *(const GAS h8_t*)(LA + off), w = *(const GAS h8_t*)(UH + off);
#pragma unroll
    for (int k = 0; k < 8; ++k) { a[k] = fast_exp((float)l[k]); u[k] = (float)w[k]; }
}
__device__ __forceinline__ void step_scan1(Frame& F) {
    const GAS _Float16* LA = (const GAS _Float16*)(F.ws + O_AA); const GAS _Float16* UH = (const GAS _Float16*)(F.ws + O_UU);
    GAS float* CA = (GAS float*)(F.ws + O_LOGFP); GAS float* CH = CA + (size_t)NB * NCK * LRU;
    if (F.tid >= 384) return;
    const int grp = F.tid / 192, th = F.tid % 192;
    for (int it = blockIdx.x * 2 + grp; it < NB * NCK; it += gridDim.x * 2) {
        const int b = it / NCK, ck = it % NCK; const size_t base = ((size_t)b * SEQ + ck * SCK) * LRU + th * 8;
        float ap[8], h[8];
#pragma unroll
        for (int k = 0; k < 8; ++k) { ap[k] = 1.f; h[k] = 0.f; }
        h8_t L[2][4], W[2][4];
#define S1_LD(bf, i0) do { _Pragma("unroll") for (int r = 0; r < 4; ++r) { L[bf][r] = *(const GAS h8_t*)(LA + base + (size_t)((i0) + r) * LRU); W[bf][r] = *(const GAS h8_t*)(UH + base + (size_t)((i0) + r) * LRU); } } while (0)
        S1_LD(0, 0);
#pragma unroll
        for (int bt = 0; bt < SCK / 4; ++bt) {
            if (bt + 1 < SCK / 4) S1_LD((bt + 1) & 1, (bt + 1) * 4);
            __builtin_amdgcn_sched_barrier(0);
#pragma unroll
            for (int r = 0; r < 4; ++r) {
#pragma unroll
                for (int k = 0; k < 8; ++k) { const float a = fast_exp((float)L[bt & 1][r][k]); ap[k] *= a; h[k] = a * h[k] + (float)W[bt & 1][r][k]; } }
            __builtin_amdgcn_sched_barrier(0);
        }
#undef S1_LD
        GAS float* ca = CA + (size_t)it * LRU + th * 8; GAS float* ch = CH + (size_t)it * LRU + th * 8;
        *(GAS f32x4*)ca = (f32x4){ap[0], ap[1], ap[2], ap[3]}; *(GAS f32x4*)(ca + 4) = (f32x4){ap[4], ap[5], ap[6], ap[7]};
        *(GAS f32x4*)ch = (f32x4){h[0], h[1], h[2], h[3]}; *(GAS f32x4*)(ch + 4) = (f32x4){h[4], h[5], h[6], h[7]};
    }
}
__device__ __forceinline__ void step_scan2(Frame& F) {
    const GAS _Float16* LA = (const GAS _Float16*)(F.ws + O_AA); const GAS _Float16* UH = (const GAS _Float16*)(F.ws + O_UU);
    const GAS float* CA = (const GAS float*)(F.ws + O_LOGFP); const GAS float* CH = CA + (size_t)NB * NCK * LRU;
    const GAS bf16_t* gy = (const GAS bf16_t*)(F.ws + O_GY); GAS bf16_t* cat = (GAS bf16_t*)(F.ws + O_CAT);
    if (F.tid >= 384) return;
    const int grp = F.tid / 192, th = F.tid % 192;
    for (int it = blockIdx.x * 2 + grp; it < NB * NCK; it += gridDim.x * 2) {
        const int b = it / NCK, ck = it % NCK; const size_t base = ((size_t)b * SEQ + ck * SCK) * LRU + th * 8;
        h8_t L[2][4], W[2][4]; u32x4 Gy[2][4];
#define S2_LD(bf, i0) do { _Pragma("unroll") for (int r = 0; r < 4; ++r) { L[bf][r] = *(const GAS h8_t*)(LA + base + (size_t)((i0) + r) * LRU); W[bf][r] = *(const GAS h8_t*)(UH + base + (size_t)((i0) + r) * LRU); \
            Gy[bf][r] = *(const GAS u32x4*)(gy + ((size_t)b * SEQ + ck * SCK + (i0) + r) * LRU + th * 8); } } while (0)
        float h[8];
#pragma unroll
        for (int k = 0; k < 8; ++k) h[k] = 0.f;
        { const GAS float* ca = CA + (size_t)(b * NCK) * LRU + th * 8; const GAS float* chh = CH + (size_t)(b * NCK) * LRU + th * 8;
          f32x4 A0[2][4], A1[2][4], C0[2][4], C1[2][4];
#define CR_LD(bf, k0) do { _Pragma("unroll") for (int r = 0; r < 4; ++r) { const int kk_ = (k0) + r < ck ? (k0) + r : (ck > 0 ? ck - 1 : 0); const size_t o_ = (size_t)kk_ * LRU; \
            A0[bf][r] = *(const GAS f32x4*)(ca + o_); A1[bf][r] = *(const GAS f32x4*)(ca + o_ + 4); C0[bf][r] = *(const GAS f32x4*)(chh + o_); C1[bf][r] = *(const GAS f32x4*)(chh + o_ + 4); } } while (0)
#define CR_DO(bf, k0) do { _Pragma("unroll") for (int r = 0; r < 4; ++r) if ((k0) + r < ck) { _Pragma("unroll") for (int k = 0; k < 4; ++k) { h[k] = A0[bf][r][k] * h[k] + C0[bf][r][k]; h[4 + k] = A1[bf][r][k] * h[4 + k] + C1[bf][r][k]; } } } while (0)
          if (ck > 0) { CR_LD(0, 0);
              for (int k0 = 0; k0 < ck; k0 += 8) { CR_LD(1, k0 + 4); __builtin_amdgcn_sched_barrier(0); CR_DO(0, k0); CR_LD(0, k0 + 8); __builtin_amdgcn_sched_barrier(0); CR_DO(1, k0 + 4); } }
#undef CR_LD
#undef CR_DO
        }
        S2_LD(0, 0);
#pragma unroll
        for (int bt = 0; bt < SCK / 4; ++bt) {
            if (bt + 1 < SCK / 4) S2_LD((bt + 1) & 1, (bt + 1) * 4);
            __builtin_amdgcn_sched_barrier(0);
#pragma unroll
            for (int r = 0; r < 4; ++r) { const size_t row = (size_t)b * SEQ + ck * SCK + bt * 4 + r; const u32x4 g = Gy[bt & 1][r]; u32x4 o;
#pragma unroll
                for (int k = 0; k < 8; ++k) h[k] = fast_exp((float)L[bt & 1][r][k]) * h[k] + (float)W[bt & 1][r][k];
#pragma unroll
                for (int k = 0; k < 4; ++k) o[k] = cvtpk(h[2 * k] * bf_lo(g[k]), h[2 * k + 1] * bf_hi(g[k]));
                *(GAS u32x4*)(cat + row * DM + th * 8) = o; }
            __builtin_amdgcn_sched_barrier(0);
        }
#undef S2_LD
    }
}
__device__ __forceinline__ void step_cprefix(Frame& F, LAS unsigned char* lds) {
    if (blockIdx.x >= NB * NH) return;
    const GAS float* p = (const GAS float*)(F.ws + O_LOGF) + (size_t)blockIdx.x * SEQ + F.tid * 8; GAS float* q = (GAS float*)(F.ws + O_CC) + (size_t)blockIdx.x * SEQ + F.tid * 8;
    LAS double* scr = (LAS double*)lds;
    const f32x4 a = *(const GAS f32x4*)p, b = *(const GAS f32x4*)(p + 4);
    double v[8];
    v[0] = (double)a[0]; v[1] = v[0] + (double)a[1]; v[2] = v[1] + (double)a[2]; v[3] = v[2] + (double)a[3];
    v[4] = v[3] + (double)b[0]; v[5] = v[4] + (double)b[1]; v[6] = v[5] + (double)b[2]; v[7] = v[6] + (double)b[3];
    scr[F.tid] = v[7];
    __syncthreads();
    double run = 0.0;
    for (int l = 0; l < 64; ++l) { const double t = scr[F.wave * 64 + l]; if (l < F.lane) run += t; }
    if (F.lane == 63) scr[512 + F.wave] = run + v[7];
    __syncthreads();
    for (int w = 0; w < F.wave; ++w) run += scr[512 + w];
    f32x4 o0, o1;
    o0[0] = (float)(run + v[0]); o0[1] = (float)(run + v[1]); o0[2] = (float)(run + v[2]); o0[3] = (float)(run + v[3]);
    o1[0] = (float)(run + v[4]); o1[1] = (float)(run + v[5]); o1[2] = (float)(run + v[6]); o1[3] = (float)(run + v[7]);
    *(GAS f32x4*)q = o0; *(GAS f32x4*)(q + 4) = o1;
    __syncthreads();
}

__device__ __forceinline__ int ord_i(float f) { const int b = __float_as_int(f); return b ^ ((b >> 31) & 0x7fffffff); }
__device__ __forceinline__ float unord_f(int k) { return __int_as_float(k ^ ((k >> 31) & 0x7fffffff)); }
template <int N> __device__ __forceinline__ void bitonic_sort_desc(int (&a)[N]) {
#pragma unroll
    for (int k = 2; k <= N; k <<= 1) {
#pragma unroll
        for (int j = k >> 1; j > 0; j >>= 1) {
#pragma unroll
            for (int i = 0; i < N; ++i) { const int l = i ^ j;
                if (l > i) { const bool desc = ((i & k) == 0); const int mx = max(a[i], a[l]), mn = min(a[i], a[l]); a[i] = desc ? mx : mn; a[l] = desc ? mn : mx; } }
        }
    }
}
__device__ __forceinline__ void bitonic_merge16_desc(int (&a)[16]) {
#pragma unroll
    for (int j = 8; j > 0; j >>= 1) {
#pragma unroll
        for (int i = 0; i < 16; ++i) { const int l = i ^ j; if (l > i) { const int mx = max(a[i], a[l]), mn = min(a[i], a[l]); a[i] = mx; a[l] = mn; } }
    }
}
__device__ __forceinline__ void top16_of_64(int (&a)[64]) {
    int g[4][16];
#pragma unroll
    for (int q = 0; q < 4; ++q) {
#pragma unroll
        for (int i = 0; i < 16; ++i) g[q][i] = a[16 * q + i];
        bitonic_sort_desc<16>(g[q]); }
#pragma unroll
    for (int i = 0; i < 16; ++i) { g[0][i] = max(g[0][i], g[1][15 - i]); g[2][i] = max(g[2][i], g[3][15 - i]); }
    bitonic_merge16_desc(g[0]); bitonic_merge16_desc(g[2]);
#pragma unroll
    for (int i = 0; i < 16; ++i) g[0][i] = max(g[0][i], g[2][15 - i]);
    bitonic_merge16_desc(g[0]);
#pragma unroll
    for (int i = 0; i < 16; ++i) a[i] = g[0][i];
}
constexpr float KOFF = 64.f;
__device__ __forceinline__ void top16_of_32(int (&a)[32]) {
    int g0[16], g1[16];
#pragma unroll
    for (int i = 0; i < 16; ++i) { g0[i] = a[i]; g1[i] = a[16 + i]; }
    bitonic_sort_desc<16>(g0); bitonic_sort_desc<16>(g1);
#pragma unroll
    for (int i = 0; i < 16; ++i) g0[i] = max(g0[i], g1[15 - i]);
    bitonic_merge16_desc(g0);
#pragma unroll
    for (int i = 0; i < 16; ++i) a[i] = g0[i];
}
__device__ __forceinline__ void subkey_top16(const GAS bf16_t* qrow  , const GAS bf16_t* sk  , int r32, int hi, int (&top)[16]) {
    bf16x8 qf[8];
#pragma unroll
    for (int ks = 0; ks < 8; ++ks) qf[ks] = *(const GAS bf16x8*)(qrow + ks * 16 + hi * 8);
    unsigned loff = (unsigned)(r32 * 128 + hi * 8) * 2u; asm volatile("" : "+v"(loff));
    int key[64];
    bf16x8 afc[8], afn[8];
#pragma unroll
    for (int ks = 0; ks < 8; ++ks) afc[ks] = *(const GAS bf16x8*)((const GAS char*)(sk + ks * 16) + loff);
#pragma unroll
    for (int kb = 0; kb < 4; ++kb) {
        if (kb < 3) {
#pragma unroll
            for (int ks = 0; ks < 8; ++ks) afn[ks] = *(const GAS bf16x8*)((const GAS char*)(sk + (kb + 1) * 32 * 128 + ks * 16) + loff); }
        f32x16 acc;
#pragma unroll
        for (int r = 0; r < 16; ++r) acc[r] = KOFF;
#pragma unroll
        for (int ks = 0; ks < 8; ++ks) acc = __builtin_amdgcn_mfma_f32_32x32x16_bf16(afc[ks], qf[ks], acc, 0, 0, 0);
#pragma unroll
        for (int ks = 0; ks < 8; ++ks) afc[ks] = afn[ks];
#pragma unroll
        for (int r = 0; r < 16; ++r) { const int id = kb * 32 + (r & 3) + 8 * (r >> 2) + 4 * hi; key[kb * 16 + r] = (__float_as_int(acc[r]) & ~127) | (127 - id); }
        __builtin_amdgcn_sched_barrier(0);
    }
    top16_of_64(key);
#pragma unroll
    for (int i = 0; i < 16; ++i) { auto r = __builtin_amdgcn_permlane32_swap((unsigned)key[15 - i], (unsigned)key[15 - i], false, false);
        const int pk = hi ? (int)r[0] : (int)r[1]; top[i] = max(key[i], pk); }
    bitonic_merge16_desc(top);
}
__device__ __forceinline__ void step_topk(Frame& F, LAS unsigned char* lds, int layer) {
    const GAS bf16_t* q16 = (const GAS bf16_t*)(F.ws + O_Q16); const GAS bf16_t* subk = (const GAS bf16_t*)(F.ws + O_SUBK) + (size_t)layer * 16 * 128 * 128;
    GAS int* IDX = (GAS int*)(F.ws + O_IDX); GAS float* GW = (GAS float*)(F.ws + O_GW);
    LAS int* scr = (LAS int*)(lds + F.wave * 16384) + F.lane * 33;
    const int r32 = F.lane & 31, hi = F.lane >> 5;
    for (int task = F.gw; task < (T / 32) * 8; task += F.ngw) {
        const int tb = task >> 3, h = task & 7; const int tok = tb * 32 + r32;
        const GAS bf16_t* qrow = q16 + (size_t)tok * DM + h * 256;
        int ta[16], tb16[16];
        subkey_top16(qrow, subk + (size_t)(h * 2 + 0) * 128 * 128, r32, hi, ta);
        subkey_top16(qrow + 128, subk + (size_t)(h * 2 + 1) * 128 * 128, r32, hi, tb16);
        float va[16], vb[16];
#pragma unroll
        for (int i = 0; i < 16; ++i) { va[i] = __int_as_float(ta[i] & ~127); vb[i] = __int_as_float(tb16[i] & ~127) - KOFF; scr[i] = 127 - (ta[i] & 127); scr[16 + i] = 127 - (tb16[i] & 127); }
        int c2[32]; int n = 0;
#pragma unroll
        for (int i = 0; i < 16; ++i)
#pragma unroll
            for (int j = 0; j < 16; ++j) if ((i + 1) * (j + 1) <= 16) { const int k = (__float_as_int(va[i] + vb[j]) & ~255) | (255 - (i * 16 + j));
                if ((n & 1) == 0) c2[n >> 1] = k; else c2[n >> 1] = hi ? k : c2[n >> 1];
                ++n; }
#pragma unroll
        for (int i = 25; i < 32; ++i) c2[i] = (int)0x80000000;
        top16_of_32(c2);
        { int mg[16];
#pragma unroll
          for (int i = 0; i < 16; ++i) { auto r = __builtin_amdgcn_permlane32_swap((unsigned)c2[15 - i], (unsigned)c2[15 - i], false, false);
              const int pk = hi ? (int)r[0] : (int)r[1]; mg[i] = max(c2[i], pk); }
          bitonic_merge16_desc(mg);
#pragma unroll
          for (int i = 0; i < 16; ++i) c2[i] = mg[i]; }
        asm volatile("s_waitcnt lgkmcnt(0)" ::: "memory");
        float sv[16], ex[16]; int ev[16]; float Z = 0.f;
#pragma unroll
        for (int r = 0; r < 16; ++r) { const int flat = 255 - (c2[r] & 255); sv[r] = __int_as_float(c2[r] & ~255); ev[r] = scr[flat >> 4] * 128 + scr[16 + (flat & 15)]; }
#pragma unroll
        for (int r = 0; r < 16; ++r) { ex[r] = fast_exp(sv[r] - sv[0]); Z += ex[r]; }
        const float iz = 1.f / Z;
        GAS int* ip = IDX + (size_t)tok * 128 + h * 16 + hi * 8; GAS float* gp = GW + (size_t)tok * 128 + h * 16 + hi * 8;
        int eo[8]; float go[8];
#pragma unroll
        for (int j = 0; j < 8; ++j) { eo[j] = hi ? ev[8 + j] : ev[j]; go[j] = (hi ? ex[8 + j] : ex[j]) * iz; }
        *(GAS u32x4*)ip = (u32x4){(unsigned)eo[0], (unsigned)eo[1], (unsigned)eo[2], (unsigned)eo[3]}; *(GAS u32x4*)(ip + 4) = (u32x4){(unsigned)eo[4], (unsigned)eo[5], (unsigned)eo[6], (unsigned)eo[7]};
        *(GAS f32x4*)gp = (f32x4){go[0], go[1], go[2], go[3]}; *(GAS f32x4*)(gp + 4) = (f32x4){go[4], go[5], go[6], go[7]};
        asm volatile("s_waitcnt lgkmcnt(0)" ::: "memory");
    }
}
__device__ __forceinline__ h2 as_h2(unsigned w) { return __builtin_bit_cast(h2, w); }
#define F4(W, s) __builtin_amdgcn_cvt_scalef32_pk_f16_fp4((W), 1.0f, (s))
#define H2F(us) ((float)__builtin_bit_cast(_Float16, (unsigned short)(us)))
__device__ __forceinline__ float sum8(float v) { v += dppf<0xB1>(v); v += dppf<0x4E>(v); v += dppf<0x141>(v); return v; }
__device__ __forceinline__ void step_upass(Frame& F, int layer, int G, LAS unsigned char* lds) {
    typedef pg8::v8i_t v8i_t;
    const int s = blockIdx.x & 7, wk = (blockIdx.x >> 3) * NWAVES + F.wave, nwk = (G >> 3) * NWAVES;
    const GAS unsigned char* UN = F.ws + O_TAB + (size_t)(layer * 2) * TAB_ONE + (size_t)s * NEXP * 128;
    const GAS int* IDX = (const GAS int*)(F.ws + O_IDX); const GAS bf16_t* xs = (const GAS bf16_t*)(F.ws + O_XS16) + s * 256;
    GAS _Float16* part = (GAS _Float16*)(F.ws + O_PART) + (size_t)s * T * 128;
    unsigned lo = (unsigned)F.lane; asm volatile("" : "+v"(lo));
    const unsigned j = lo >> 3, p = lo & 7, c = lo & 15, kq = lo >> 4;
    LAS unsigned char* img = lds + F.wave * 16384; LAS unsigned char* xrow = lds + 131072 + F.wave * 256;
    LAS unsigned char* wrp = img + j * 128 + ((p ^ j) << 4);
    const LAS unsigned char* rd0 = img + c * 128 + ((kq ^ (c & 7)) << 4);
    const LAS unsigned char* rd1 = img + c * 128 + (((4 + kq) ^ (c & 7)) << 4);
    const int tlast = wk + ((T - 1 - wk) / nwk) * nwk;
#define U_LOADID(ID, t_, q_) do { const int tt_ = (t_) <= tlast ? (t_) : tlast; _Pragma("unroll") for (int b = 0; b < 4; ++b) ID[b] = IDX[(size_t)tt_ * 128 + (q_) * 32 + 8 * b + j]; } while (0)
#define U_LOADX(t_) do { const int tt_ = (t_) <= tlast ? (t_) : tlast; xn = *(const GAS u32x2*)(xs + (size_t)tt_ * DM + lo * 4); } while (0)
    const __amdgpu_buffer_rsrc_t urs = __builtin_amdgcn_make_buffer_rsrc((void*)(unsigned char*)UN, 0, NEXP * 128, 0x00020000);
#define U_ISSUE(UB, ID) do { _Pragma("unroll") for (int b = 0; b < 4; ++b) UB[b] = __builtin_amdgcn_raw_buffer_load_b128(urs, ID[b] * 128 + (int)p * 16, 0, 16); } while (0)
#define U_WRITE(UB, q_) do { _Pragma("unroll") for (int b = 0; b < 4; ++b) *(LAS u32x4*)(wrp + (4 * (q_) + b) * 1024) = UB[b]; } while (0)
#define U_MM(g0) do { u32x4 a0[4], a1[4]; _Pragma("unroll") for (int g = 0; g < 4; ++g) { a0[g] = *(const LAS u32x4*)(rd0 + ((g0) + g) * 2048); a1[g] = *(const LAS u32x4*)(rd1 + ((g0) + g) * 2048); } \
        _Pragma("unroll") for (int g = 0; g < 4; ++g) { \
            f32x4 c_ = __builtin_amdgcn_mfma_scale_f32_16x16x128_f8f6f4((v8i_t){(int)a0[g].x, (int)a0[g].y, (int)a0[g].z, (int)a0[g].w, 0, 0, 0, 0}, bop0, zero4, 4, 0, 0, 127, 0, 127); \
            acc[(g0) + g] = __builtin_amdgcn_mfma_scale_f32_16x16x128_f8f6f4((v8i_t){(int)a1[g].x, (int)a1[g].y, (int)a1[g].z, (int)a1[g].w, 0, 0, 0, 0}, bop1, c_, 4, 0, 0, 127, 0, 127); } } while (0)
    int idA[4], idB[4]; u32x4 u0[4], u1[4], u2[4], u3[4]; u32x2 xc, xn;
    U_LOADID(idA, wk, 0); U_LOADID(idB, wk, 1); U_LOADX(wk);
    U_ISSUE(u0, idA); U_LOADID(idA, wk, 2);
    U_ISSUE(u1, idB); U_LOADID(idB, wk, 3);
    U_ISSUE(u2, idA); U_LOADID(idA, wk + nwk, 0);
    xc = xn;
    for (int t = wk; t < T; t += nwk) {
        U_ISSUE(u3, idB); U_LOADID(idB, t + nwk, 1); U_LOADX(t + nwk);
        const float x0 = bf_lo(xc.x), x1 = bf_hi(xc.x), x2 = bf_lo(xc.y), x3 = bf_hi(xc.y);
        const float amax = wave_max(fmaxf(fmaxf(fabsf(x0), fabsf(x1)), fmaxf(fabsf(x2), fabsf(x3))));
        const float sc = fmaxf(amax, 1e-20f) * (1.f / 448.f), qs = __builtin_amdgcn_rcpf(sc);
        { int pk = __builtin_amdgcn_cvt_pk_fp8_f32(x0 * qs, x1 * qs, 0, false); pk = __builtin_amdgcn_cvt_pk_fp8_f32(x2 * qs, x3 * qs, pk, true); *(LAS int*)(xrow + lo * 4) = pk; }
        U_WRITE(u0, 0);
        U_ISSUE(u0, idA); U_LOADID(idA, t + nwk, 2);
        U_WRITE(u1, 1);
        U_ISSUE(u1, idB); U_LOADID(idB, t + nwk, 3);
        U_WRITE(u2, 2);
        U_ISSUE(u2, idA); U_LOADID(idA, t + 2 * nwk, 0);
        U_WRITE(u3, 3);
        v8i_t bop0, bop1;
        { const u32x4 b00 = *(const LAS u32x4*)(xrow + kq * 16), b01 = *(const LAS u32x4*)(xrow + 64 + kq * 16), b10 = *(const LAS u32x4*)(xrow + 128 + kq * 16), b11 = *(const LAS u32x4*)(xrow + 192 + kq * 16);
          bop0 = (v8i_t){(int)b00.x, (int)b00.y, (int)b00.z, (int)b00.w, (int)b01.x, (int)b01.y, (int)b01.z, (int)b01.w};
          bop1 = (v8i_t){(int)b10.x, (int)b10.y, (int)b10.z, (int)b10.w, (int)b11.x, (int)b11.y, (int)b11.z, (int)b11.w}; }
        const f32x4 zero4 = {0.f, 0.f, 0.f, 0.f};
        f32x4 acc[8];
        U_MM(0); U_MM(4);
        f32x4 o = acc[0];
#pragma unroll
        for (int m = 1; m < 8; ++m) o = ((c & 7) == (unsigned)m) ? acc[m] : o;
        { const h2 o0 = {(_Float16)(o[0] * sc), (_Float16)(o[1] * sc)}, o1 = {(_Float16)(o[2] * sc), (_Float16)(o[3] * sc)};
          __builtin_nontemporal_store((u32x2){__builtin_bit_cast(unsigned, o0), __builtin_bit_cast(unsigned, o1)}, (GAS u32x2*)(part + (size_t)t * 128 + 16 * (c & 7) + 4 * kq)); }
        xc = xn;
    }
#undef U_LOADID
#undef U_LOADX
#undef U_ISSUE
#undef U_WRITE
#undef U_MM
}
__device__ __forceinline__ void step_peer_reduce(Frame& F, int layer) {
    const GAS _Float16* part = (const GAS _Float16*)(F.ws + O_PART); const GAS float* GW = (const GAS float*)(F.ws + O_GW); const GAS int* IDX = (const GAS int*)(F.ws + O_IDX);
    const GAS float* rowss = (const GAS float*)(F.ws + O_ROWSS); GAS unsigned char* W8 = F.ws + O_W8;
    const GAS unsigned char* SU = F.ws + O_TAB + (size_t)(layer * 2) * TAB_ONE + TAB_NIB; const GAS unsigned char* SV = SU + TAB_ONE;
    constexpr int NIT = T * 2;
    struct SA { int id; float gw, rs; float p[8]; }; struct SB { u32x4 su, sv; };
#define RA(X, it_) do { const int ii_ = (it_) < NIT ? (it_) : NIT - 1; const size_t i_ = (size_t)ii_ * 64 + F.lane; X.id = IDX[i_]; X.gw = GW[i_]; X.rs = rowss[(size_t)(ii_ >> 1) * 32 + (F.lane & 31)]; \
        _Pragma("unroll") for (int s = 0; s < 8; ++s) X.p[s] = (float)part[(size_t)s * T * 128 + i_]; } while (0)
#define RB(Y, X) do { Y.su = *(const GAS u32x4*)(SU + (size_t)X.id * 16); Y.sv = *(const GAS u32x4*)(SV + (size_t)X.id * 16); } while (0)
#define RC(X, Y, it_) do { if ((it_) < NIT) { const size_t i_ = (size_t)(it_) * 64 + F.lane; const float r = rsqrtf(wave_sum(X.rs) * (0.5f / DM) + EPS); float d = 0.f; \
        _Pragma("unroll") for (int s = 0; s < 8; ++s) d += X.p[s] * (float)__builtin_bit_cast(_Float16, (unsigned short)(Y.su[s >> 1] >> (16 * (s & 1)))); \
        const float w = X.gw * gelu_tanh(d * r) * 256.f; \
        _Pragma("unroll") for (int s = 0; s < 8; ++s) { const float ws = w * (float)__builtin_bit_cast(_Float16, (unsigned short)(Y.sv[s >> 1] >> (16 * (s & 1)))); \
            W8[(size_t)s * T * 128 + i_] = (unsigned char)(__builtin_amdgcn_cvt_pk_fp8_f32(ws, 0.f, 0, false) & 0xff); } } } while (0)
    SA a0, a1, a2; SB b0, b1;
    RA(a0, F.gw); RA(a1, F.gw + F.ngw); RB(b0, a0);
    for (int it = F.gw; it < NIT; it += F.ngw) {
        RA(a2, it + 2 * F.ngw); RB(b1, a1);
        RC(a0, b0, it);
        a0 = a1; a1 = a2; b0 = b1;
    }
#undef RA
#undef RB
#undef RC
}
__device__ __forceinline__ void step_vpass(Frame& F, int layer, int G, bool dry, LAS unsigned char* lds) {
    typedef pg8::v8i_t v8i_t;
    const int s = blockIdx.x & 7, wk = (blockIdx.x >> 3) * NWAVES + F.wave, nwk = (G >> 3) * NWAVES;
    const GAS unsigned char* VN = F.ws + O_TAB + (size_t)(layer * 2 + 1) * TAB_ONE + (size_t)s * NEXP * 128;
    const GAS int* IDX = (const GAS int*)(F.ws + O_IDX); const GAS unsigned char* W8 = F.ws + O_W8 + (size_t)s * T * 128;
    GAS bf16_t* xs = (GAS bf16_t*)(F.ws + O_XS16); GAS float* rsp = (GAS float*)(F.ws + O_RSP);
    unsigned lo = (unsigned)F.lane; asm volatile("" : "+v"(lo));
    const unsigned j = lo >> 3, p = lo & 7, c = lo & 15, kq = lo >> 4;
    LAS unsigned char* img = lds + F.wave * 16384;
    LAS unsigned char* wrp = img + j * 128 + ((p ^ j) << 4);
    const unsigned rdrow = (unsigned)(size_t)img + (32 * kq + c) * 128, csw = (c & 7) << 4;
    const int tlast = wk + ((T - 1 - wk) / nwk) * nwk;
    LAS float* wfl = (LAS float*)(lds + 131072); GAS float* logfp = (GAS float*)(F.ws + O_LOGFP);
    if (layer == 0) { const GAS float* wf = (const GAS float*)(F.ws + O_WF) + s * 256;
        for (int i = F.tid; i < NH * 64; i += NTHREADS) *(LAS f32x4*)(wfl + (i >> 6) * 256 + (i & 63) * 4) = *(const GAS f32x4*)(wf + (size_t)(i >> 6) * DM + (i & 63) * 4);
        __syncthreads(); }
#define V_LOADID(ID, t_, q_) do { const int tt_ = (t_) <= tlast ? (t_) : tlast; _Pragma("unroll") for (int b = 0; b < 4; ++b) ID[b] = IDX[(size_t)tt_ * 128 + (q_) * 32 + 8 * b + j]; } while (0)
#define V_LOADW(t_) do { const int tt_ = (t_) <= tlast ? (t_) : tlast; wn0 = *(const GAS u32x4*)(W8 + (size_t)tt_ * 128 + kq * 16); wn1 = *(const GAS u32x4*)(W8 + (size_t)tt_ * 128 + 64 + kq * 16); } while (0)
    const __amdgpu_buffer_rsrc_t vrs = __builtin_amdgcn_make_buffer_rsrc((void*)(unsigned char*)VN, 0, NEXP * 128, 0x00020000);
#define V_ISSUE(VB, ID) do { _Pragma("unroll") for (int b = 0; b < 4; ++b) VB[b] = __builtin_amdgcn_raw_buffer_load_b128(vrs, ID[b] * 128 + (int)p * 16, 0, 16); } while (0)
#define V_WRITE(VB, q_) do { _Pragma("unroll") for (int b = 0; b < 4; ++b) *(LAS u32x4*)(wrp + (4 * (q_) + b) * 1024) = VB[b]; } while (0)
#define TR4(dst, va, off) asm volatile("ds_read_b64_tr_b4 %0, %1 offset:%2" : "=&v"(dst) : "v"(va), "i"(off) : "memory")
#define V_MM(cc) do { const unsigned va0 = rdrow + (((cc) << 4) ^ csw), va1 = rdrow + ((((cc) + 1) << 4) ^ csw); u32x2 t00, t01, t10, t11, t20, t21, t30, t31; \
        TR4(t00, va0, 0); TR4(t01, va0, 2048); TR4(t10, va0, 8); TR4(t11, va0, 2056); TR4(t20, va1, 0); TR4(t21, va1, 2048); TR4(t30, va1, 8); TR4(t31, va1, 2056); \
        asm volatile("s_waitcnt lgkmcnt(0)" ::: "memory"); __builtin_amdgcn_sched_barrier(0); \
        o = __builtin_amdgcn_mfma_scale_f32_16x16x128_f8f6f4((v8i_t){(int)t00.x, (int)t00.y, (int)t01.x, (int)t01.y, 0, 0, 0, 0}, bop, o, 4, 0, 0, 127, 0, SBV(2 * (cc))); \
        o = __builtin_amdgcn_mfma_scale_f32_16x16x128_f8f6f4((v8i_t){(int)t10.x, (int)t10.y, (int)t11.x, (int)t11.y, 0, 0, 0, 0}, bop, o, 4, 0, 0, 127, 0, SBV(2 * (cc) + 1)); \
        o = __builtin_amdgcn_mfma_scale_f32_16x16x128_f8f6f4((v8i_t){(int)t20.x, (int)t20.y, (int)t21.x, (int)t21.y, 0, 0, 0, 0}, bop, o, 4, 0, 0, 127, 0, SBV(2 * (cc) + 2)); \
        o = __builtin_amdgcn_mfma_scale_f32_16x16x128_f8f6f4((v8i_t){(int)t30.x, (int)t30.y, (int)t31.x, (int)t31.y, 0, 0, 0, 0}, bop, o, 4, 0, 0, 127, 0, SBV(2 * (cc) + 3)); } while (0)
#define SBV(nb_) ((c == (unsigned)(nb_)) ? 119 : 0)
    int idA[4], idB[4]; u32x4 v0[4], v1[4], v2[4], v3[4]; u32x4 w0, w1, wn0, wn1;
    V_LOADID(idA, wk, 0); V_LOADID(idB, wk, 1); V_LOADW(wk);
    V_ISSUE(v0, idA); V_LOADID(idA, wk, 2);
    V_ISSUE(v1, idB); V_LOADID(idB, wk, 3);
    V_ISSUE(v2, idA); V_LOADID(idA, wk + nwk, 0);
    w0 = wn0; w1 = wn1;
    for (int t = wk; t < T; t += nwk) {
        V_ISSUE(v3, idB); V_LOADID(idB, t + nwk, 1); V_LOADW(t + nwk);
        GAS bf16_t* xb = xs + (size_t)t * DM + s * 256 + c * 16 + kq * 4;
        f32x4 x2; { const u32x2 w = *(const GAS u32x2*)xb; x2 = (f32x4){bf_lo(w.x), bf_hi(w.x), bf_lo(w.y), bf_hi(w.y)}; }
        V_WRITE(v0, 0);
        V_ISSUE(v0, idA); V_LOADID(idA, t + nwk, 2);
        V_WRITE(v1, 1);
        V_ISSUE(v1, idB); V_LOADID(idB, t + nwk, 3);
        V_WRITE(v2, 2);
        V_ISSUE(v2, idA); V_LOADID(idA, t + 2 * nwk, 0);
        V_WRITE(v3, 3);
        const v8i_t bop = {(int)w0.x, (int)w0.y, (int)w0.z, (int)w0.w, (int)w1.x, (int)w1.y, (int)w1.z, (int)w1.w};
        f32x4 o = {0.f, 0.f, 0.f, 0.f};
        V_MM(0); V_MM(2); V_MM(4); V_MM(6);
        x2 += o;
        if (layer == 1 && !dry) __builtin_nontemporal_store(x2, (GAS f32x4*)(F.out + (size_t)t * DM + s * 256 + c * 16 + kq * 4));
        if (layer == 0 && !dry) {
            { u32x2 ow; ow.x = cvtpk(x2[0], x2[1]); ow.y = cvtpk(x2[2], x2[3]); __builtin_nontemporal_store(ow, (GAS u32x2*)xb); }
            const float sst = wave_sum((x2[0] * x2[0] + x2[1] * x2[1]) + (x2[2] * x2[2] + x2[3] * x2[3]));
            if (lo == 0) rsp[(size_t)t * 8 + s] = sst;
        }
        if (layer == 0) {
            f32x4 gw[NH];
#pragma unroll
            for (int h = 0; h < NH; ++h) gw[h] = *(const LAS f32x4*)(wfl + h * 256 + c * 16 + kq * 4);
            __builtin_amdgcn_sched_barrier(0);
            float ph[NH];
#pragma unroll
            for (int h = 0; h < NH; ++h) ph[h] = (x2[0] * gw[h][0] + x2[1] * gw[h][1]) + (x2[2] * gw[h][2] + x2[3] * gw[h][3]);
#pragma unroll
            for (int h = 0; h < NH; ++h) ph[h] += dppf<0xB1>(ph[h]);
#pragma unroll
            for (int h = 0; h < NH; ++h) ph[h] += dppf<0x4E>(ph[h]);
#pragma unroll
            for (int h = 0; h < NH; ++h) ph[h] += dppf<0x141>(ph[h]);
#pragma unroll
            for (int h = 0; h < NH; ++h) ph[h] += dppf<0x140>(ph[h]);
            float sel = 0.f;
#pragma unroll
            for (int h = 0; h < NH; ++h) sel = (c == (unsigned)h) ? ph[h] : sel;
            sel = xsum16(sel); sel = xsum32(sel);
            if (lo < (unsigned)NH && !dry) logfp[((size_t)t * 8 + s) * NH + lo] = sel;
        }
        w0 = wn0; w1 = wn1;
    }
#undef V_LOADID
#undef V_LOADW
#undef V_ISSUE
#undef V_WRITE
#undef TR4
#undef V_MM
#undef SBV
}
#undef F4
#undef H2F
__device__ __forceinline__ void step_logf(Frame& F) {
    const GAS float* lp = (const GAS float*)(F.ws + O_LOGFP); const GAS float* rsp = (const GAS float*)(F.ws + O_RSP); GAS float* logf = (GAS float*)(F.ws + O_LOGF);
    unsigned lo = (unsigned)F.lane; asm volatile("" : "+v"(lo));
    const unsigned h = lo & 15, g = lo >> 4; const unsigned hh = h < (unsigned)NH ? h : 0u;
    for (int t0 = F.gw * 4; t0 < T; t0 += F.ngw * 4) {
        const int t = t0 + (int)g;
        float pz[8]; f32x4 q0, q1;
#pragma unroll
        for (int s = 0; s < 8; ++s) pz[s] = lp[((size_t)t * 8 + s) * NH + hh];
        q0 = *(const GAS f32x4*)(rsp + (size_t)t * 8); q1 = *(const GAS f32x4*)(rsp + (size_t)t * 8 + 4);
        const float z0 = ((pz[0] + pz[1]) + (pz[2] + pz[3])) + ((pz[4] + pz[5]) + (pz[6] + pz[7]));
        const float r1 = rsqrtf(((q0[0] + q0[1]) + (q0[2] + q0[3]) + (q1[0] + q1[1]) + (q1[2] + q1[3])) * (1.f / DM) + EPS);
        if (h < (unsigned)NH) { const float z = z0 * r1 + F.in(I_SBF)[h];
            logf[((size_t)(t / SEQ) * NH + h) * SEQ + (t % SEQ)] = fminf(z, 0.f) - log1p_pos(fast_exp(-fabsf(z))); }
    }
}

#define XB_TMO      128
#define XB_XCNT(j)  (256  + 64 * (j))
#define XB_XSUB(j)  (1280 + 64 * (j))
#define XB_XGEN(j)  (2304 + 64 * (j))
#define XB_TOP      3328
#define XB_TOPGEN   3392
#define XCD_BAR_WORDS 3456
#define XB_SPIN_CAP (1u << 20)
__device__ __forceinline__ unsigned xb_ld(unsigned* p)              { return __hip_atomic_load(p, __ATOMIC_RELAXED, __HIP_MEMORY_SCOPE_AGENT); }
__device__ __forceinline__ unsigned xb_add(unsigned* p, unsigned v) { return __hip_atomic_fetch_add(p, v, __ATOMIC_RELAXED, __HIP_MEMORY_SCOPE_AGENT); }
__device__ __forceinline__ unsigned xb_xcc_id() { return (unsigned)__builtin_amdgcn_s_getreg((3 << 11) | 20) & 0xFu; }
#define XB_SPIN(cond, bar) do { unsigned _sp = 0; while (cond) { __builtin_amdgcn_s_sleep(1); \
    if ((++_sp & 255u) == 0u) { if (xb_ld(&(bar)[XB_TMO])) break; if (_sp > XB_SPIN_CAP) { atomicAdd(&(bar)[XB_TMO], 1u); break; } } } } while (0)
struct XcdBarrier { unsigned* bar; unsigned x; volatile LAS unsigned* st; };
__device__ __forceinline__ XcdBarrier xcd_barrier_post(unsigned* bar, volatile LAS unsigned* st) {
    XcdBarrier b; b.bar = bar; b.x = xb_xcc_id(); b.st = st;
    if (threadIdx.x == 0) (void)xb_add(&bar[XB_XCNT(b.x)], 1u);
    return b;
}
__device__ __forceinline__ void xcd_barrier_complete(unsigned* bar, unsigned x, unsigned& nloc, unsigned& nx) {
    const unsigned G = gridDim.x * gridDim.y * gridDim.z;
    unsigned sum, cnt, mine, sp = 0u;
    for (;;) {
        sum = 0u; cnt = 0u; mine = 0u;
#pragma unroll
        for (unsigned j = 0; j < 16; ++j) { const unsigned c = xb_ld(&bar[XB_XCNT(j)]); sum += c; cnt += (c > 0u) ? 1u : 0u; mine = (j == x) ? c : mine; }
        if (sum == G) break;
        __builtin_amdgcn_s_sleep(1);
        if ((++sp & 255u) == 0u) { if (xb_ld(&bar[XB_TMO])) break; if (sp > XB_SPIN_CAP) { atomicAdd(&bar[XB_TMO], 1u); break; } }
    }
    nloc = mine > 0u ? mine : 1u; nx = cnt > 0u ? cnt : 1u;
}
__device__ __forceinline__ void xcd_barrier(const XcdBarrier& b, int wave_s) {
    asm volatile("s_waitcnt vmcnt(0)" ::: "memory");
    __syncthreads();
    int ln_; asm volatile("v_mbcnt_lo_u32_b32 %0, -1, 0\n\tv_mbcnt_hi_u32_b32 %0, -1, %0" : "=v"(ln_));
    if (wave_s == 0 && ln_ == 0) {
        unsigned* bar = b.bar;
        __builtin_amdgcn_s_waitcnt(0);
        unsigned nloc = b.st[0], nx = b.st[1];
        if (nloc == 0u) { xcd_barrier_complete(bar, b.x, nloc, nx); b.st[0] = nloc; b.st[1] = nx; }
        const unsigned old = xb_add(&bar[XB_XSUB(b.x)], 1u);
        const unsigned gen = old / nloc;
        if (old + 1u == (gen + 1u) * nloc) {
            __builtin_amdgcn_fence(__ATOMIC_RELEASE, "agent");
            asm volatile("s_waitcnt vmcnt(0)" ::: "memory");
            const unsigned og = xb_add(&bar[XB_TOP], 1u);
            const unsigned tg = og / nx;
            if (og + 1u == (tg + 1u) * nx) xb_add(&bar[XB_TOPGEN], 1u);
            else XB_SPIN(xb_ld(&bar[XB_TOPGEN]) == tg, bar);
            __builtin_amdgcn_fence(__ATOMIC_ACQUIRE, "agent");
            xb_add(&bar[XB_XGEN(b.x)], 1u);
            asm volatile("s_waitcnt vmcnt(0)" ::: "memory");
        } else {
            XB_SPIN(xb_ld(&bar[XB_XGEN(b.x)]) == gen, bar);
            __builtin_amdgcn_fence(__ATOMIC_ACQUIRE, "agent");
            asm volatile("s_waitcnt vmcnt(0)" ::: "memory");
        }
    }
    __syncthreads();
}

constexpr int CONV1_SPLIT = 2 * 6144;
constexpr int BAR_LDS_OFF = 147456 - 64;
constexpr int LDS_BYTES = 147456;
enum { ST_PROLOGUE = 0, ST_G_IN0, ST_G_MKV0, ST_G_MKV1, ST_CONV, ST_G_GATE, ST_A_MEM0, ST_SCAN1, ST_SCAN2, ST_G_OUT0, ST_G_PQ0, ST_TOPK0, ST_UPASS0, ST_PRED0, ST_VPASS0,
       ST_G_L1, ST_CPREFIX, ST_A_FOX, ST_A_MEM1, ST_G_OUT1, ST_G_PQ1, ST_TOPK1, ST_UPASS1, ST_PRED1, ST_VPASS1, N_STEPS };
constexpr unsigned SYNC_AFTER = (1u << ST_PROLOGUE) | (1u << ST_G_MKV1) | (1u << ST_CONV) | (1u << ST_A_MEM0) | (1u << ST_SCAN1) | (1u << ST_SCAN2) | (1u << ST_G_OUT0) | (1u << ST_G_PQ0) |
                                (1u << ST_TOPK0) | (1u << ST_UPASS0) | (1u << ST_PRED0) | (1u << ST_VPASS0) | (1u << ST_G_L1) | (1u << ST_CPREFIX) | (1u << ST_A_MEM1) | (1u << ST_G_OUT1) | (1u << ST_G_PQ1) | (1u << ST_TOPK1) | (1u << ST_UPASS1) | (1u << ST_PRED1);
constexpr unsigned GEMM_STEPS = (1u << ST_G_IN0) | (1u << ST_G_MKV0) | (1u << ST_G_MKV1) | (1u << ST_G_GATE) | (1u << ST_G_OUT0) | (1u << ST_G_PQ0) | (1u << ST_G_L1) | (1u << ST_G_OUT1) | (1u << ST_G_PQ1);
constexpr unsigned ATTN_STEPS = (1u << ST_A_MEM0) | (1u << ST_A_FOX) | (1u << ST_A_MEM1);

struct Args { const float* in[N_IN]; float* out; unsigned char* ws; int lo, hi; };

__global__ void __launch_bounds__(NTHREADS, 2) yoco_fwd(Args args) {
    extern __shared__ __attribute__((aligned(16))) unsigned char lds[];
    volatile LAS unsigned* bst = (volatile LAS unsigned*)((LAS unsigned char*)lds + BAR_LDS_OFF);
    if (threadIdx.x == 0) { bst[0] = 0u; bst[1] = 0u; }
    __syncthreads();
    const XcdBarrier gbar = xcd_barrier_post((unsigned*)(args.ws + O_CTL), bst);
    const int G = gridDim.x;
    const int wave_s = __builtin_amdgcn_readfirstlane(threadIdx.x >> 6);
#ifndef DUP_MASK
#define DUP_MASK 0u
#endif
    for (int st = args.lo; st < args.hi; ++st) {
      const int nrep = ((DUP_MASK >> st) & 1u) ? 2 : 1;
      for (int rep = 0; rep < nrep; ++rep) {
        unsigned char* ws0 = args.ws; asm volatile("" : "+s"(ws0));
        GAS unsigned char* ws = (GAS unsigned char*)ws0;
#define LANE_ID(v) asm volatile("v_mbcnt_lo_u32_b32 %0, -1, 0\n\tv_mbcnt_hi_u32_b32 %0, -1, %0" : "=v"(v))
#define MAKE_TID(v) do { LANE_ID(v); v += wave_s * 64; } while (0)
#define MAKE_FRAME(F) Frame F; F.ws = ws; F.in_ = args.in; F.out = (GAS float*)args.out; { int t0_; MAKE_TID(t0_); F.tid = t0_; } F.lane = F.tid & 63; F.wave = wave_s; \
        F.gw = blockIdx.x * NWAVES + F.wave; F.ngw = gridDim.x * NWAVES; F.gtid = blockIdx.x * NTHREADS + F.tid; F.ngt = gridDim.x * NTHREADS
        if (st == ST_G_L1) { MAKE_FRAME(F); step_logf(F); }
        if ((GEMM_STEPS >> st) & 1u) {
            pg8::Gemm g; Epi E; E.ws = ws; E.resid = nullptr; E.outf = nullptr; E.o16 = nullptr; E.ssq = nullptr; E.gate_b = nullptr; int shift = 0;
            switch (st) {
            case ST_G_IN0:  g = {(const GAS bf16_t*)(ws + O_XS16), (const GAS bf16_t*)(ws + O_WIN0), T, NIN0, DM, DM, DM, 0}; E.mode = EM_IN0; break;
            case ST_G_MKV0: g = {(const GAS bf16_t*)(ws + O_MEMN), (const GAS bf16_t*)(ws + O_WMKV), NMROW, 1024, DM, DM, DM, 0}; E.mode = EM_MKV; E.o16 = (GAS bf16_t*)(ws + O_MKV); E.ssq = (GAS float*)(ws + O_MKSS); shift = 128; break;
            case ST_G_MKV1: g = {(const GAS bf16_t*)(ws + O_MEMN) + (size_t)NMROW * DM, (const GAS bf16_t*)(ws + O_WMKV) + (size_t)1024 * DM, NMROW, 1024, DM, DM, DM, 0}; E.mode = EM_MKV;
                            E.o16 = (GAS bf16_t*)(ws + O_MKV) + (size_t)NMROW * NL1; E.ssq = (GAS float*)(ws + O_MKSS) + NMROW * 112; shift = 144; break;
            case ST_G_GATE: g = {(const GAS bf16_t*)(ws + O_XC), (const GAS bf16_t*)(ws + O_WGATE), T, 12 * 256, 128, LRU, 128, 128}; E.mode = EM_GATE; E.gate_b = (const GAS float*)args.in[I_AGATEB]; break;
            case ST_G_OUT0: g = {(const GAS bf16_t*)(ws + O_CAT), (const GAS bf16_t*)(ws + O_WOUT0), T, DM, DM, DM, DM, 0}; E.mode = EM_RES; E.resid = (const GAS float*)args.in[I_X]; E.outf = (GAS float*)args.out; break;
            case ST_G_PQ0:  g = {(const GAS bf16_t*)(ws + O_XS16), (const GAS bf16_t*)(ws + O_WQ0), T, DM, DM, DM, DM, 0}; E.mode = EM_PQ; E.o16 = (GAS bf16_t*)(ws + O_Q16); break;
            case ST_G_L1:   g = {(const GAS bf16_t*)(ws + O_XS16), (const GAS bf16_t*)(ws + O_WL1), T, NL1, DM, DM, DM, 0}; E.mode = EM_L1; break;
            case ST_G_OUT1: g = {(const GAS bf16_t*)(ws + O_CAT), (const GAS bf16_t*)(ws + O_WOUT1), T, DM, DM, DM, DM, 0}; E.mode = EM_RES; E.resid = nullptr; break;
            default:        g = {(const GAS bf16_t*)(ws + O_XS16), (const GAS bf16_t*)(ws + O_WQ1), T, DM, DM, DM, DM, 0}; E.mode = EM_PQ; E.o16 = (GAS bf16_t*)(ws + O_Q16); break;
            }
            pg8::StaticOrder S; S.init(g.M, g.N, G, (int)((blockIdx.x + G - shift) % G));
#ifndef DIS_GEMM
            { int tg_; MAKE_TID(tg_);
              pg8::gemm_phase<Epi, false>((LAS unsigned char*)lds, g, S, E, tg_); }
#endif
            if (st == ST_G_MKV1 && blockIdx.x >= 160) { MAKE_FRAME(F); convert_tables(F, 1, 0, CONV1_SPLIT, (blockIdx.x - 160) * NWAVES + F.wave, (G - 160) * NWAVES); }
        } else if ((ATTN_STEPS >> st) & 1u) {
            const int nun = st == ST_A_FOX ? 3 : 1;
            for (int ui = 0; ui < nun; ++ui) {
                att::BlockRef r;
                if (st == ST_A_FOX) {
                    const int i = blockIdx.x, x = i & 15, bh = (i >> 4) + 16 * ui, qb = ui == 0 ? x : (ui == 1 ? 15 - x : ((x * 5 + 3) & 15));
                    const int b = bh / NH, h = bh % NH; const size_t row0 = (size_t)b * SEQ + qb * 256;
                    const GAS bf16_t* z = (const GAS bf16_t*)(ws + O_ZL1);
                    r.Q = z + row0 * NL1 + 3072 + h * 128; r.K = z + (size_t)b * SEQ * NL1 + h * 128; r.V = z + (size_t)b * SEQ * NL1 + 1536 + h * 128;
                    r.O = (GAS bf16_t*)(ws + O_CAT) + row0 * DM + h * 128;
                    const GAS float* ss = (const GAS float*)(ws + O_SSL1);
                    r.qss = ss + row0 * 112 + (12 + h) * 4; r.kss = ss + (size_t)b * SEQ * 112 + h * 4; r.cc = (const GAS float*)(ws + O_CC) + (size_t)bh * SEQ; r.gg = (const GAS float*)(ws + O_GG) + 384;
                    r.P0 = qb * 256; r.skv = SEQ;
                } else {
                    const int l = st == ST_A_MEM0 ? 0 : 1; const int i = blockIdx.x, qblk = i >> 2, h = i & 3, b = qblk >> 4; const size_t row0 = (size_t)qblk * 256;
                    r.Q = (const GAS bf16_t*)(ws + O_ZL1) + row0 * NL1 + 4608 + h * 128; r.qss = (const GAS float*)(ws + O_SSL1) + row0 * 112 + (24 + h) * 4;
                    const GAS bf16_t* kv = (const GAS bf16_t*)(ws + O_MKV) + ((size_t)l * NMROW + b * NMEM) * NL1;
                    r.K = kv + h * 128; r.V = kv + 512 + h * 128; r.kss = (const GAS float*)(ws + O_MKSS) + ((size_t)l * NMROW + b * NMEM) * 112 + h * 4;
                    r.O = (GAS bf16_t*)(ws + O_CAT) + row0 * DM + LRU + h * 128; r.cc = nullptr; r.gg = (const GAS float*)(ws + O_GG) + 128 * (1 + l);
                    r.P0 = SEQ; r.skv = NMEM;
                }
                att::Seam S;
                int tid_u; MAKE_TID(tid_u);
#ifndef DIS_ATTN
                if (st == ST_A_FOX) { att::attn_prime(r, (char*)lds, S, tid_u); att::attn_block(r, (char*)lds, S, tid_u); }
                else att::mem_attn_unit(r, (char*)lds, tid_u);
#endif
            }
        } else {
            MAKE_FRAME(F);
            switch (st) {
#ifndef DIS_MISC
            case ST_PROLOGUE: step_prologue(F, (LAS unsigned char*)lds); break;
            case ST_CONV: step_conv(F); break;
            case ST_SCAN1: step_scan1(F); break;
            case ST_SCAN2: step_scan2(F); break;
#endif
#ifndef DIS_TOPK
            case ST_TOPK0: step_topk(F, (LAS unsigned char*)lds, 0); break;
            case ST_TOPK1: step_topk(F, (LAS unsigned char*)lds, 1); break;
#endif
#ifndef DIS_GATHER
            case ST_UPASS0: step_upass(F, 0, G, (LAS unsigned char*)lds); break;
            case ST_UPASS1: step_upass(F, 1, G, (LAS unsigned char*)lds); break;
            case ST_PRED0: step_peer_reduce(F, 0); break;
            case ST_PRED1: step_peer_reduce(F, 1); break;
            case ST_VPASS0: step_vpass(F, 0, G, rep + 1 < nrep, (LAS unsigned char*)lds); break;
            case ST_VPASS1: step_vpass(F, 1, G, rep + 1 < nrep, (LAS unsigned char*)lds); break;
#endif
#ifndef DIS_MISC
            case ST_CPREFIX: step_cprefix(F, (LAS unsigned char*)lds); convert_tables(F, 1, G > 160 ? CONV1_SPLIT : 0, 2 * NEXP, F.gw, F.ngw); break;
#endif
            default: break;
            }
        }
        if (rep + 1 < nrep) xcd_barrier(gbar, wave_s);
      }
        if (((SYNC_AFTER >> st) & 1u) && st + 1 < args.hi) xcd_barrier(gbar, wave_s);
    }
}

#ifndef N_LAUNCH_MODE
#define N_LAUNCH_MODE 1
#endif
extern "C" void kernel_launch(void* const* d_in, const int* in_sizes, int n_in, void* d_out, int out_size, void* d_ws, size_t ws_size, hipStream_t stream) {
    static int grid = 0;
    if (grid == 0) {
        if (n_in != N_IN || in_sizes[0] != T * DM || out_size != T * DM || ws_size < WS_END) {
            fprintf(stderr, "kernel_launch: unexpected shapes (n_in %d, in0 %d, out %d, ws %zu, need %zu)\n", n_in, n_in > 0 ? in_sizes[0] : -1, out_size, ws_size, (size_t)WS_END); grid = -1; return; }
        int dev = 0, cus = 0, per_cu = 0;
        hipGetDevice(&dev); hipDeviceGetAttribute(&cus, hipDeviceAttributeMultiprocessorCount, dev);
        hipFuncSetAttribute((const void*)yoco_fwd, hipFuncAttributeMaxDynamicSharedMemorySize, LDS_BYTES);
        hipOccupancyMaxActiveBlocksPerMultiprocessor(&per_cu, (const void*)yoco_fwd, NTHREADS, LDS_BYTES);
        if (per_cu < 1) { fprintf(stderr, "kernel_launch: occupancy query says %d blocks per CU\n", per_cu); grid = -1; return; }
        grid = cus - cus % 8;
        (void)hipGetLastError();
    }
    if (grid < 0) return;
    Args a{};
    for (int i = 0; i < N_IN; ++i) a.in[i] = (const float*)d_in[i];
    a.out = (float*)d_out; a.ws = (unsigned char*)d_ws;
    if (hipMemsetAsync((char*)d_ws + O_CTL, 0, 65536, stream) != hipSuccess) { fprintf(stderr, "kernel_launch: memset of the barrier words failed\n"); return; }
    if (N_LAUNCH_MODE == 1) {
        a.lo = 0; a.hi = N_STEPS;
        hipLaunchKernelGGL(yoco_fwd, dim3(grid), dim3(NTHREADS), LDS_BYTES, stream, a);
        hipError_t e = hipPeekAtLastError();
        if (e != hipSuccess) fprintf(stderr, "launch failed: %s (grid %d)\n", hipGetErrorString(e), grid);
    } else {
        int lo = 0;
        for (int s = 0; s < N_STEPS; ++s) {
            if (((SYNC_AFTER >> s) & 1u) || s == N_STEPS - 1) {
                a.lo = lo; a.hi = s + 1; lo = s + 1;
                void* params[] = {&a};
                hipError_t e = hipLaunchCooperativeKernel((const void*)yoco_fwd, dim3(grid), dim3(NTHREADS), params, LDS_BYTES, stream);
                if (e != hipSuccess) { fprintf(stderr, "launch failed: %s\n", hipGetErrorString(e)); break; }
            }
        }
    }
}
```

Before: 2.370 ms.

## Restructure norm-stat layouts, stage PEER subkeys in LDS, and localize causal conv

```diff
diff --git a/kernel.hip b/kernel.hip
--- a/kernel.hip
+++ b/kernel.hip
@@ -247,7 +247,7 @@
                             for (int j = 0; j < 4; ++j) { v0[j] = gelu_tanh(v0[j]); v1[j] = gelu_tanh(v1[j]); } }
                         st8(base + (size_t)row * ld + colt + bj * 128 + cin, v0, v1);
                         if (kind == 2) { float s = sq8(v0, v1); s = xsum16(s); s = xsum32(s);
-                            if (fq == 0) qmss[(size_t)row * 112 + (24 + (u.pn - 12) * 2 + bj) * 4 + wc] = s; } } }
+                            if (fq == 0) qmss[((size_t)(24 + (u.pn - 12) * 2 + bj) * T + row) * 4 + wc] = s; } } }
         } else if (mode == EM_MKV) {
 #pragma unroll
             for (int ai = 0; ai < 2; ++ai)
@@ -257,29 +257,30 @@
                     for (int bj = 0; bj < 2; ++bj) { const f32x4 v0 = acc[ai][bj][m][0], v1 = acc[ai][bj][m][1];
                         st8(o16 + (size_t)row * NL1 + u.pn * 256 + bj * 128 + cin, v0, v1);
                         if (u.pn < 2) { float s = sq8(v0, v1); s = xsum16(s); s = xsum32(s);
-                            if (fq == 0) ssq[(size_t)row * 112 + (u.pn * 2 + bj) * 4 + wc] = s; } } }
+                            if (fq == 0) ssq[((size_t)(u.pn * 2 + bj) * NMROW + row) * 4 + wc] = s; } } }
         } else if (mode == EM_GATE) {
             const int ch = u.pn * 128 + cin;
             const GAS bf16_t* xc = (const GAS bf16_t*)(ws + O_XC); GAS _Float16* LA = (GAS _Float16*)(ws + O_AA); GAS _Float16* UH = (GAS _Float16*)(ws + O_UU);
             const GAS float* spl = (const GAS float*)(ws + O_SPL) + ch; const GAS float* gb = gate_b + u.pn * 256 + cin;
-#pragma unroll
-            for (int n = 0; n < 2; ++n) {
-                const f32x4 sp = *(const GAS f32x4*)(spl + 4 * n), br = *(const GAS f32x4*)(gb + 4 * n), bi = *(const GAS f32x4*)(gb + 128 + 4 * n);
-#pragma unroll
-                for (int ai = 0; ai < 2; ++ai)
-#pragma unroll
-                    for (int m = 0; m < 4; ++m) { const int row = row0 + ai * 128 + m * 16;
-                        const u32x2 xw = *(const GAS u32x2*)(xc + (size_t)row * LRU + ch + 4 * n);
-                        const f32x4 xv = {bf_lo(xw.x), bf_hi(xw.x), bf_lo(xw.y), bf_hi(xw.y)};
-                        float lav[4], uvv[4];
-#pragma unroll
-                        for (int j = 0; j < 4; ++j) { const float r = sigmoidf_(acc[ai][0][m][n][j] + br[j]), ig = sigmoidf_(acc[ai][1][m][n][j] + bi[j]);
-                            const float la = -8.f * r * sp[j];
-                            lav[j] = la; uvv[j] = __builtin_amdgcn_sqrtf(one_minus_exp(2.f * la)) * (ig * xv[j]); }
-                        { const h2 l0 = {(_Float16)lav[0], (_Float16)lav[1]}, l1 = {(_Float16)lav[2], (_Float16)lav[3]}, u0 = {(_Float16)uvv[0], (_Float16)uvv[1]}, u1 = {(_Float16)uvv[2], (_Float16)uvv[3]};
-                          *(GAS u32x2*)(LA + (size_t)row * LRU + ch + 4 * n) = (u32x2){__builtin_bit_cast(unsigned, l0), __builtin_bit_cast(unsigned, l1)};
-                          *(GAS u32x2*)(UH + (size_t)row * LRU + ch + 4 * n) = (u32x2){__builtin_bit_cast(unsigned, u0), __builtin_bit_cast(unsigned, u1)}; } }
-            }
+            f32x4 sp[2], br[2], bi[2];
+#pragma unroll
+            for (int n = 0; n < 2; ++n) { sp[n] = *(const GAS f32x4*)(spl + 4 * n); br[n] = *(const GAS f32x4*)(gb + 4 * n); bi[n] = *(const GAS f32x4*)(gb + 128 + 4 * n); }
+            u32x4 xwn = *(const GAS u32x4*)(xc + (size_t)row0 * LRU + ch);
+#pragma unroll
+            for (int it = 0; it < 8; ++it) { const int ai = it >> 2, m = it & 3; const int row = row0 + ai * 128 + m * 16;
+                const u32x4 xw = xwn;
+                if (it + 1 < 8) xwn = *(const GAS u32x4*)(xc + (size_t)(row0 + ((it + 1) >> 2) * 128 + ((it + 1) & 3) * 16) * LRU + ch);
+                u32x4 lw, uw;
+#pragma unroll
+                for (int n = 0; n < 2; ++n) { const f32x4 xv = {bf_lo(xw[2 * n]), bf_hi(xw[2 * n]), bf_lo(xw[2 * n + 1]), bf_hi(xw[2 * n + 1])};
+                    float lav[4], uvv[4];
+#pragma unroll
+                    for (int j = 0; j < 4; ++j) { const float r = sigmoidf_(acc[ai][0][m][n][j] + br[n][j]), ig = sigmoidf_(acc[ai][1][m][n][j] + bi[n][j]);
+                        const float la = -8.f * r * sp[n][j];
+                        lav[j] = la; uvv[j] = __builtin_amdgcn_sqrtf(one_minus_exp(2.f * la)) * (ig * xv[j]); }
+                    const h2 l0 = {(_Float16)lav[0], (_Float16)lav[1]}, l1 = {(_Float16)lav[2], (_Float16)lav[3]}, u0 = {(_Float16)uvv[0], (_Float16)uvv[1]}, u1 = {(_Float16)uvv[2], (_Float16)uvv[3]};
+                    lw[2 * n] = __builtin_bit_cast(unsigned, l0); lw[2 * n + 1] = __builtin_bit_cast(unsigned, l1); uw[2 * n] = __builtin_bit_cast(unsigned, u0); uw[2 * n + 1] = __builtin_bit_cast(unsigned, u1); }
+                *(GAS u32x4*)(LA + (size_t)row * LRU + ch) = lw; *(GAS u32x4*)(UH + (size_t)row * LRU + ch) = uw; }
         } else if (mode == EM_RES) {
             GAS bf16_t* xs = (GAS bf16_t*)(ws + O_XS16); GAS float* rowss = (GAS float*)(ws + O_ROWSS);
 #pragma unroll
@@ -319,7 +320,7 @@
                     for (int bj = 0; bj < 2; ++bj) { const f32x4 v0 = acc[ai][bj][m][0] * r, v1 = acc[ai][bj][m][1] * r;
                         st8(zl1 + (size_t)row * NL1 + u.pn * 256 + bj * 128 + cin, v0, v1);
                         if (slot0 >= 0) { float s = sq8(v0, v1); s = xsum16(s); s = xsum32(s);
-                            if (fq == 0) ssl1[(size_t)row * 112 + (slot0 + bj) * 4 + wc] = s; } } }
+                            if (fq == 0) ssl1[((size_t)(slot0 + bj) * T + row) * 4 + wc] = s; } } }
         }
     }
 };
@@ -424,7 +425,7 @@
 
 struct BlockRef { const GAS bf16_t* Q; const GAS bf16_t* K; const GAS bf16_t* V; GAS bf16_t* O; const GAS float* qss; const GAS float* kss; const GAS float* cc; const GAS float* gg;
                   int P0, skv; };
-constexpr int LDQ = 5120, LDK = 5120, LDO = 2048, LDSS = 112;
+constexpr int LDQ = 5120, LDK = 5120, LDO = 2048, LDSS = 4;
 struct Seam { bf16x8 qr[8]; bf16x8 st_v0, st_v1, st_k0, st_k1; int jlo; };
 #define ROWK(p, k0, rr) ((p) + (size_t)((k0) + (rr)) * LDK + sc)
 #define VMW() asm volatile("s_waitcnt vmcnt(0)" ::: "memory")
@@ -656,7 +657,7 @@
         unsigned pk = __builtin_amdgcn_cvt_scalef32_pk_fp4_f32(0u, x[0] * qs, x[1] * qs, 1.0f, 0); pk = __builtin_amdgcn_cvt_scalef32_pk_fp4_f32(pk, x[2] * qs, x[3] * qs, 1.0f, 1);
         *(GAS unsigned short*)(R.dst + ((size_t)c * NEXP + R.row) * 128 + F.lane * 2) = (unsigned short)pk;
         shv = (F.lane == c) ? sh : shv; }
-    if (F.lane < 8) *(GAS unsigned short*)(R.dst + TAB_NIB + ((size_t)R.row * 8 + F.lane) * 2) = __builtin_bit_cast(unsigned short, shv);
+    if (F.lane < 8) *(GAS unsigned short*)(F.ws + O_TAB + (size_t)(layer * 2) * TAB_ONE + TAB_NIB + (size_t)R.row * 32 + R.which * 16 + F.lane * 2) = __builtin_bit_cast(unsigned short, shv);
 }
 __device__ __forceinline__ void convert_tables(Frame& F, int layer, int ibeg, int iend, int wk, int nwk) {
     if (ibeg + wk >= iend) return;
@@ -703,7 +704,9 @@
     for (int it = F.gw; it < NITEMS; it += F.ngw) { float wv[32]; TrItem d; TR_DESC(d, it); tr_load(d, wv, F.lane); tr_proc(d, wv, scr, F.lane); }
 #undef TR_DESC
     { const GAS float* sk = F.in(I_PSUBK); GAS bf16_t* o = (GAS bf16_t*)(ws + O_SUBK);
-      for (int i = F.gtid; i < 2 * 16 * 128 * 128 / 2; i += F.ngt) *(GAS unsigned*)(o + 2 * i) = cvtpk(sk[2 * i], sk[2 * i + 1]); }
+      for (int i = F.gtid; i < 2 * 16 * 128 * 128 / 2; i += F.ngt) { const int e = 2 * i, hs = e >> 14, key = (e >> 7) & 127, d = e & 127;
+          const int dst = (hs << 14) + ((((key >> 5) * 8 + (d >> 4)) * 32 + (key & 31)) << 4) + (d & 15);
+          *(GAS unsigned*)(o + dst) = cvtpk(sk[e], sk[e + 1]); } }
     { GAS float* wf = (GAS float*)(ws + O_WF); const GAS float* w = F.in(I_SWKVF); const GAS float* g = F.in(I_SNORM);
       for (int i = F.gtid; i < 12 * DM; i += F.ngt) { const int j = i / DM, k = i % DM; wf[i] = w[(size_t)k * 3084 + 3072 + j] * g[k]; } }
     { GAS float* spl = (GAS float*)(ws + O_SPL); const GAS float* lam = F.in(I_ALAMBDA);
@@ -753,6 +756,39 @@
 #undef CV_LOADU
 #undef CV_PROCU
 }
+__device__ __forceinline__ void step_conv_local(Frame& F, int G) {
+    const GAS bf16_t* zx = (const GAS bf16_t*)(F.ws + O_ZX); GAS bf16_t* xc = (GAS bf16_t*)(F.ws + O_XC);
+    const GAS float* cw = F.in(I_ACONVW); const GAS float* cb = F.in(I_ACONVB);
+    constexpr int RUN = 16;
+    pg8::StaticOrder S; S.init(T, 12 * 256, G, (int)blockIdx.x);
+    unsigned lo = (unsigned)F.lane; asm volatile("" : "+v"(lo));
+    const int tbk = 2 * F.wave + (int)(lo >> 5); const unsigned chl = (lo & 31) * 4;
+    struct CvU { f32x4 w[4], b; u32x2 r[RUN + 3]; };
+#define CVL_ADDR(i_, ok_, t0_, ch_) do { pg8::Unit un_; ok_ = S.next((i_), un_); if (ok_) { t0_ = un_.pm * 256 + tbk * RUN; ch_ = un_.pn * 128 + chl; } } while (0)
+#define CVL_LOAD(U, t0_, ch_) do { _Pragma("unroll") for (int k = 0; k < 4; ++k) U.w[k] = *(const GAS f32x4*)(cw + k * LRU + ch_); U.b = *(const GAS f32x4*)(cb + ch_); \
+        const bool first_ = ((t0_) & (SEQ - 1)) == 0; \
+        _Pragma("unroll") for (int i = 0; i < RUN + 3; ++i) U.r[i] = (i < 3 && first_) ? (u32x2){0u, 0u} : *(const GAS u32x2*)(zx + (size_t)((t0_) - 3 + i) * LRU + ch_); } while (0)
+#define CVL_PROC(U, t0_, ch_) do { _Pragma("unroll") for (int i = 0; i < RUN; ++i) { f32x4 a = U.b; \
+            _Pragma("unroll") for (int k = 0; k < 4; ++k) { const u32x2 q = U.r[i + k]; \
+                a[0] = fmaf(U.w[k][0], bf_lo(q.x), a[0]); a[1] = fmaf(U.w[k][1], bf_hi(q.x), a[1]); a[2] = fmaf(U.w[k][2], bf_lo(q.y), a[2]); a[3] = fmaf(U.w[k][3], bf_hi(q.y), a[3]); } \
+            u32x2 o; o.x = cvtpk(a[0], a[1]); o.y = cvtpk(a[2], a[3]); *(GAS u32x2*)(xc + (size_t)((t0_) + i) * LRU + ch_) = o; } } while (0)
+    CvU A, B; int ta = 0, tb = 0; unsigned ca = 0, cbb = 0; bool oka, okb;
+    CVL_ADDR(0, oka, ta, ca);
+    if (oka) CVL_LOAD(A, ta, ca);
+    for (int i = 0; oka; i += 2) {
+        CVL_ADDR(i + 1, okb, tb, cbb);
+        if (okb) CVL_LOAD(B, tb, cbb);
+        CVL_PROC(A, ta, ca);
+        oka = false; if (okb) CVL_ADDR(i + 2, oka, ta, ca);
+        if (oka) CVL_LOAD(A, ta, ca);
+        if (okb) CVL_PROC(B, tb, cbb);
+    }
+#undef CVL_ADDR
+#undef CVL_LOAD
+#undef CVL_PROC
+    asm volatile("s_waitcnt vmcnt(0)" ::: "memory");
+    __syncthreads();
+}
 constexpr int SCK = 32, NCK = SEQ / SCK;
 typedef _Float16 h8_t __attribute__((ext_vector_type(8)));
 __device__ __forceinline__ void scan_load(const GAS _Float16* LA, const GAS _Float16* UH, size_t off, float (&a)[8], float (&u)[8]) {
@@ -865,6 +901,13 @@
         }
     }
 }
+__device__ __forceinline__ void sort16_desc(int (&a)[16]) {
+    constexpr int P[60][2] = {{0,13},{1,12},{2,15},{3,14},{4,8},{5,6},{7,11},{9,10}, {0,5},{1,7},{2,9},{3,4},{6,13},{8,14},{10,15},{11,12}, {0,1},{2,3},{4,5},{6,8},{7,9},{10,11},{12,13},{14,15},
+        {0,2},{1,3},{4,10},{5,11},{6,7},{8,9},{12,14},{13,15}, {1,2},{3,12},{4,6},{5,7},{8,10},{9,11},{13,14}, {1,4},{2,6},{5,8},{7,10},{9,13},{11,14}, {2,4},{3,6},{9,12},{11,13},
+        {3,5},{6,8},{7,9},{10,12}, {3,4},{5,6},{7,8},{9,10},{11,12}, {6,7},{8,9}};
+#pragma unroll
+    for (int c = 0; c < 60; ++c) { const int i = P[c][0], j = P[c][1]; const int mx = max(a[i], a[j]), mn = min(a[i], a[j]); a[i] = mx; a[j] = mn; }
+}
 __device__ __forceinline__ void bitonic_merge16_desc(int (&a)[16]) {
 #pragma unroll
     for (int j = 8; j > 0; j >>= 1) {
@@ -878,7 +921,7 @@
     for (int q = 0; q < 4; ++q) {
 #pragma unroll
         for (int i = 0; i < 16; ++i) g[q][i] = a[16 * q + i];
-        bitonic_sort_desc<16>(g[q]); }
+        sort16_desc(g[q]); }
 #pragma unroll
     for (int i = 0; i < 16; ++i) { g[0][i] = max(g[0][i], g[1][15 - i]); g[2][i] = max(g[2][i], g[3][15 - i]); }
     bitonic_merge16_desc(g[0]); bitonic_merge16_desc(g[2]);
@@ -893,7 +936,7 @@
     int g0[16], g1[16];
 #pragma unroll
     for (int i = 0; i < 16; ++i) { g0[i] = a[i]; g1[i] = a[16 + i]; }
-    bitonic_sort_desc<16>(g0); bitonic_sort_desc<16>(g1);
+    sort16_desc(g0); sort16_desc(g1);
 #pragma unroll
     for (int i = 0; i < 16; ++i) g0[i] = max(g0[i], g1[15 - i]);
     bitonic_merge16_desc(g0);
@@ -904,16 +947,16 @@
     bf16x8 qf[8];
 #pragma unroll
     for (int ks = 0; ks < 8; ++ks) qf[ks] = *(const GAS bf16x8*)(qrow + ks * 16 + hi * 8);
-    unsigned loff = (unsigned)(r32 * 128 + hi * 8) * 2u; asm volatile("" : "+v"(loff));
+    unsigned loff = (unsigned)(r32 * 16 + hi * 8) * 2u; asm volatile("" : "+v"(loff));
     int key[64];
     bf16x8 afc[8], afn[8];
 #pragma unroll
-    for (int ks = 0; ks < 8; ++ks) afc[ks] = *(const GAS bf16x8*)((const GAS char*)(sk + ks * 16) + loff);
+    for (int ks = 0; ks < 8; ++ks) afc[ks] = *(const GAS bf16x8*)((const GAS char*)(sk + ks * 512) + loff);
 #pragma unroll
     for (int kb = 0; kb < 4; ++kb) {
         if (kb < 3) {
 #pragma unroll
-            for (int ks = 0; ks < 8; ++ks) afn[ks] = *(const GAS bf16x8*)((const GAS char*)(sk + (kb + 1) * 32 * 128 + ks * 16) + loff); }
+            for (int ks = 0; ks < 8; ++ks) afn[ks] = *(const GAS bf16x8*)((const GAS char*)(sk + ((kb + 1) * 8 + ks) * 512) + loff); }
         f32x16 acc;
 #pragma unroll
         for (int r = 0; r < 16; ++r) acc[r] = KOFF;
@@ -931,17 +974,51 @@
         const int pk = hi ? (int)r[0] : (int)r[1]; top[i] = max(key[i], pk); }
     bitonic_merge16_desc(top);
 }
-__device__ __forceinline__ void step_topk(Frame& F, LAS unsigned char* lds, int layer) {
+__device__ __forceinline__ void subkey_top16_lds(const GAS bf16_t* qrow, const LAS unsigned char* tb, int r32, int hi, int (&top)[16]) {
+    bf16x8 qf[8];
+#pragma unroll
+    for (int ks = 0; ks < 8; ++ks) qf[ks] = *(const GAS bf16x8*)(qrow + ks * 16 + hi * 8);
+    unsigned loff = (unsigned)(r32 * 16 + hi * 8) * 2u; asm volatile("" : "+v"(loff));
+    int key[64];
+#pragma unroll
+    for (int kb = 0; kb < 4; ++kb) {
+        bf16x8 af[8];
+#pragma unroll
+        for (int ks = 0; ks < 8; ++ks) af[ks] = *(const LAS bf16x8*)(tb + (kb * 8 + ks) * 1024 + loff);
+        f32x16 acc;
+#pragma unroll
+        for (int r = 0; r < 16; ++r) acc[r] = KOFF;
+#pragma unroll
+        for (int ks = 0; ks < 8; ++ks) acc = __builtin_amdgcn_mfma_f32_32x32x16_bf16(af[ks], qf[ks], acc, 0, 0, 0);
+#pragma unroll
+        for (int r = 0; r < 16; ++r) { const int id = kb * 32 + (r & 3) + 8 * (r >> 2) + 4 * hi; key[kb * 16 + r] = (__float_as_int(acc[r]) & ~127) | (127 - id); }
+        __builtin_amdgcn_sched_barrier(0);
+    }
+    top16_of_64(key);
+#pragma unroll
+    for (int i = 0; i < 16; ++i) { auto r = __builtin_amdgcn_permlane32_swap((unsigned)key[15 - i], (unsigned)key[15 - i], false, false);
+        const int pk = hi ? (int)r[0] : (int)r[1]; top[i] = max(key[i], pk); }
+    bitonic_merge16_desc(top);
+}
+__device__ __forceinline__ void step_topk(Frame& F, LAS unsigned char* lds, int layer, int G) {
+    pg8::StaticOrder SO; SO.init(T, DM, G, (int)blockIdx.x);
+    LAS unsigned char* tab = lds + 69632;
     const GAS bf16_t* q16 = (const GAS bf16_t*)(F.ws + O_Q16); const GAS bf16_t* subk = (const GAS bf16_t*)(F.ws + O_SUBK) + (size_t)layer * 16 * 128 * 128;
     GAS int* IDX = (GAS int*)(F.ws + O_IDX); GAS float* GW = (GAS float*)(F.ws + O_GW);
-    LAS int* scr = (LAS int*)(lds + F.wave * 16384) + F.lane * 33;
+    LAS int* scr = (LAS int*)(lds + F.wave * 8448) + F.lane * 33;
     const int r32 = F.lane & 31, hi = F.lane >> 5;
-    for (int task = F.gw; task < (T / 32) * 8; task += F.ngw) {
-        const int tb = task >> 3, h = task & 7; const int tok = tb * 32 + r32;
+    for (int ui = 0; ; ++ui) {
+        pg8::Unit un; if (!SO.next(ui, un)) break;
+        const int tb = un.pm * 8 + F.wave, h = un.pn; const int tok = tb * 32 + r32;
+        __syncthreads();
+        { const GAS unsigned char* src = (const GAS unsigned char*)(subk + (size_t)(h * 2) * 128 * 128);
+#pragma unroll
+          for (int i = 0; i < 8; ++i) *(LAS u32x4*)(tab + (i * NTHREADS + F.tid) * 16) = *(const GAS u32x4*)(src + (i * NTHREADS + F.tid) * 16); }
+        __syncthreads();
         const GAS bf16_t* qrow = q16 + (size_t)tok * DM + h * 256;
         int ta[16], tb16[16];
-        subkey_top16(qrow, subk + (size_t)(h * 2 + 0) * 128 * 128, r32, hi, ta);
-        subkey_top16(qrow + 128, subk + (size_t)(h * 2 + 1) * 128 * 128, r32, hi, tb16);
+        subkey_top16_lds(qrow, tab, r32, hi, ta);
+        subkey_top16_lds(qrow + 128, tab + 32768, r32, hi, tb16);
         float va[16], vb[16];
 #pragma unroll
         for (int i = 0; i < 16; ++i) { va[i] = __int_as_float(ta[i] & ~127); vb[i] = __int_as_float(tb16[i] & ~127) - KOFF; scr[i] = 127 - (ta[i] & 127); scr[16 + i] = 127 - (tb16[i] & 127); }
@@ -1051,7 +1128,7 @@
     struct SA { int id; float gw, rs; float p[8]; }; struct SB { u32x4 su, sv; };
 #define RA(X, it_) do { const int ii_ = (it_) < NIT ? (it_) : NIT - 1; const size_t i_ = (size_t)ii_ * 64 + F.lane; X.id = IDX[i_]; X.gw = GW[i_]; X.rs = rowss[(size_t)(ii_ >> 1) * 32 + (F.lane & 31)]; \
         _Pragma("unroll") for (int s = 0; s < 8; ++s) X.p[s] = (float)part[(size_t)s * T * 128 + i_]; } while (0)
-#define RB(Y, X) do { Y.su = *(const GAS u32x4*)(SU + (size_t)X.id * 16); Y.sv = *(const GAS u32x4*)(SV + (size_t)X.id * 16); } while (0)
+#define RB(Y, X) do { Y.su = *(const GAS u32x4*)(SU + (size_t)X.id * 32); Y.sv = *(const GAS u32x4*)(SU + (size_t)X.id * 32 + 16); } while (0)
 #define RC(X, Y, it_) do { if ((it_) < NIT) { const size_t i_ = (size_t)(it_) * 64 + F.lane; const float r = rsqrtf(wave_sum(X.rs) * (0.5f / DM) + EPS); float d = 0.f; \
         _Pragma("unroll") for (int s = 0; s < 8; ++s) d += X.p[s] * (float)__builtin_bit_cast(_Float16, (unsigned short)(Y.su[s >> 1] >> (16 * (s & 1)))); \
         const float w = X.gw * gelu_tanh(d * r) * 256.f; \
@@ -1227,23 +1304,24 @@
             if (og + 1u == (tg + 1u) * nx) xb_add(&bar[XB_TOPGEN], 1u);
             else XB_SPIN(xb_ld(&bar[XB_TOPGEN]) == tg, bar);
             __builtin_amdgcn_fence(__ATOMIC_ACQUIRE, "agent");
+            asm volatile("s_waitcnt vmcnt(0)" ::: "memory");
             xb_add(&bar[XB_XGEN(b.x)], 1u);
             asm volatile("s_waitcnt vmcnt(0)" ::: "memory");
         } else {
             XB_SPIN(xb_ld(&bar[XB_XGEN(b.x)]) == gen, bar);
-            __builtin_amdgcn_fence(__ATOMIC_ACQUIRE, "agent");
+            asm volatile("buffer_inv sc0" ::: "memory");
             asm volatile("s_waitcnt vmcnt(0)" ::: "memory");
         }
     }
     __syncthreads();
 }
 
-constexpr int CONV1_SPLIT = 2 * 6144;
+constexpr int CONV1_SPLIT = 2 * 7680;
 constexpr int BAR_LDS_OFF = 147456 - 64;
 constexpr int LDS_BYTES = 147456;
 enum { ST_PROLOGUE = 0, ST_G_IN0, ST_G_MKV0, ST_G_MKV1, ST_CONV, ST_G_GATE, ST_A_MEM0, ST_SCAN1, ST_SCAN2, ST_G_OUT0, ST_G_PQ0, ST_TOPK0, ST_UPASS0, ST_PRED0, ST_VPASS0,
        ST_G_L1, ST_CPREFIX, ST_A_FOX, ST_A_MEM1, ST_G_OUT1, ST_G_PQ1, ST_TOPK1, ST_UPASS1, ST_PRED1, ST_VPASS1, N_STEPS };
-constexpr unsigned SYNC_AFTER = (1u << ST_PROLOGUE) | (1u << ST_G_MKV1) | (1u << ST_CONV) | (1u << ST_A_MEM0) | (1u << ST_SCAN1) | (1u << ST_SCAN2) | (1u << ST_G_OUT0) | (1u << ST_G_PQ0) |
+constexpr unsigned SYNC_AFTER = (1u << ST_PROLOGUE) | (1u << ST_G_MKV1) | (1u << ST_A_MEM0) | (1u << ST_SCAN1) | (1u << ST_SCAN2) | (1u << ST_G_OUT0) | (1u << ST_G_PQ0) |
                                 (1u << ST_TOPK0) | (1u << ST_UPASS0) | (1u << ST_PRED0) | (1u << ST_VPASS0) | (1u << ST_G_L1) | (1u << ST_CPREFIX) | (1u << ST_A_MEM1) | (1u << ST_G_OUT1) | (1u << ST_G_PQ1) | (1u << ST_TOPK1) | (1u << ST_UPASS1) | (1u << ST_PRED1);
 constexpr unsigned GEMM_STEPS = (1u << ST_G_IN0) | (1u << ST_G_MKV0) | (1u << ST_G_MKV1) | (1u << ST_G_GATE) | (1u << ST_G_OUT0) | (1u << ST_G_PQ0) | (1u << ST_G_L1) | (1u << ST_G_OUT1) | (1u << ST_G_PQ1);
 constexpr unsigned ATTN_STEPS = (1u << ST_A_MEM0) | (1u << ST_A_FOX) | (1u << ST_A_MEM1);
@@ -1277,7 +1355,7 @@
             case ST_G_IN0:  g = {(const GAS bf16_t*)(ws + O_XS16), (const GAS bf16_t*)(ws + O_WIN0), T, NIN0, DM, DM, DM, 0}; E.mode = EM_IN0; break;
             case ST_G_MKV0: g = {(const GAS bf16_t*)(ws + O_MEMN), (const GAS bf16_t*)(ws + O_WMKV), NMROW, 1024, DM, DM, DM, 0}; E.mode = EM_MKV; E.o16 = (GAS bf16_t*)(ws + O_MKV); E.ssq = (GAS float*)(ws + O_MKSS); shift = 128; break;
             case ST_G_MKV1: g = {(const GAS bf16_t*)(ws + O_MEMN) + (size_t)NMROW * DM, (const GAS bf16_t*)(ws + O_WMKV) + (size_t)1024 * DM, NMROW, 1024, DM, DM, DM, 0}; E.mode = EM_MKV;
-                            E.o16 = (GAS bf16_t*)(ws + O_MKV) + (size_t)NMROW * NL1; E.ssq = (GAS float*)(ws + O_MKSS) + NMROW * 112; shift = 144; break;
+                            E.o16 = (GAS bf16_t*)(ws + O_MKV) + (size_t)NMROW * NL1; E.ssq = (GAS float*)(ws + O_MKSS) + (size_t)4 * NMROW * 4; shift = 144; break;
             case ST_G_GATE: g = {(const GAS bf16_t*)(ws + O_XC), (const GAS bf16_t*)(ws + O_WGATE), T, 12 * 256, 128, LRU, 128, 128}; E.mode = EM_GATE; E.gate_b = (const GAS float*)args.in[I_AGATEB]; break;
             case ST_G_OUT0: g = {(const GAS bf16_t*)(ws + O_CAT), (const GAS bf16_t*)(ws + O_WOUT0), T, DM, DM, DM, DM, 0}; E.mode = EM_RES; E.resid = (const GAS float*)args.in[I_X]; E.outf = (GAS float*)args.out; break;
             case ST_G_PQ0:  g = {(const GAS bf16_t*)(ws + O_XS16), (const GAS bf16_t*)(ws + O_WQ0), T, DM, DM, DM, DM, 0}; E.mode = EM_PQ; E.o16 = (GAS bf16_t*)(ws + O_Q16); break;
@@ -1302,13 +1380,13 @@
                     r.Q = z + row0 * NL1 + 3072 + h * 128; r.K = z + (size_t)b * SEQ * NL1 + h * 128; r.V = z + (size_t)b * SEQ * NL1 + 1536 + h * 128;
                     r.O = (GAS bf16_t*)(ws + O_CAT) + row0 * DM + h * 128;
                     const GAS float* ss = (const GAS float*)(ws + O_SSL1);
-                    r.qss = ss + row0 * 112 + (12 + h) * 4; r.kss = ss + (size_t)b * SEQ * 112 + h * 4; r.cc = (const GAS float*)(ws + O_CC) + (size_t)bh * SEQ; r.gg = (const GAS float*)(ws + O_GG) + 384;
+                    r.qss = ss + ((size_t)(12 + h) * T + row0) * 4; r.kss = ss + ((size_t)h * T + (size_t)b * SEQ) * 4; r.cc = (const GAS float*)(ws + O_CC) + (size_t)bh * SEQ; r.gg = (const GAS float*)(ws + O_GG) + 384;
                     r.P0 = qb * 256; r.skv = SEQ;
                 } else {
                     const int l = st == ST_A_MEM0 ? 0 : 1; const int i = blockIdx.x, qblk = i >> 2, h = i & 3, b = qblk >> 4; const size_t row0 = (size_t)qblk * 256;
-                    r.Q = (const GAS bf16_t*)(ws + O_ZL1) + row0 * NL1 + 4608 + h * 128; r.qss = (const GAS float*)(ws + O_SSL1) + row0 * 112 + (24 + h) * 4;
+                    r.Q = (const GAS bf16_t*)(ws + O_ZL1) + row0 * NL1 + 4608 + h * 128; r.qss = (const GAS float*)(ws + O_SSL1) + ((size_t)(24 + h) * T + row0) * 4;
                     const GAS bf16_t* kv = (const GAS bf16_t*)(ws + O_MKV) + ((size_t)l * NMROW + b * NMEM) * NL1;
-                    r.K = kv + h * 128; r.V = kv + 512 + h * 128; r.kss = (const GAS float*)(ws + O_MKSS) + ((size_t)l * NMROW + b * NMEM) * 112 + h * 4;
+                    r.K = kv + h * 128; r.V = kv + 512 + h * 128; r.kss = (const GAS float*)(ws + O_MKSS) + ((size_t)(l * 4 + h) * NMROW + b * NMEM) * 4;
                     r.O = (GAS bf16_t*)(ws + O_CAT) + row0 * DM + LRU + h * 128; r.cc = nullptr; r.gg = (const GAS float*)(ws + O_GG) + 128 * (1 + l);
                     r.P0 = SEQ; r.skv = NMEM;
                 }
@@ -1324,13 +1402,13 @@
             switch (st) {
 #ifndef DIS_MISC
             case ST_PROLOGUE: step_prologue(F, (LAS unsigned char*)lds); break;
-            case ST_CONV: step_conv(F); break;
+            case ST_CONV: step_conv_local(F, G); break;
             case ST_SCAN1: step_scan1(F); break;
             case ST_SCAN2: step_scan2(F); break;
 #endif
 #ifndef DIS_TOPK
-            case ST_TOPK0: step_topk(F, (LAS unsigned char*)lds, 0); break;
-            case ST_TOPK1: step_topk(F, (LAS unsigned char*)lds, 1); break;
+            case ST_TOPK0: step_topk(F, (LAS unsigned char*)lds, 0, G); break;
+            case ST_TOPK1: step_topk(F, (LAS unsigned char*)lds, 1, G); break;
 #endif
 #ifndef DIS_GATHER
             case ST_UPASS0: step_upass(F, 0, G, (LAS unsigned char*)lds); break;
```

Measured after the change: 2.259 ms. 4.7% less time.
